# Optimization experiments

Measured on AMD Instinct MI355X. Metric: run time of the kernel, lower is better.

## Reference

```python
"""Two layers of a hybrid diffusion / flow-matching backbone over latent tokens with an un-noised context prefix.
Inputs: x (BATCH, SEQ, D_MODEL) noisy latent tokens on a GRID_W-wide latent grid; c (BATCH, D_MODEL) conditioning vector;
ctx (BATCH, CTX_LEN, D_MODEL) context tokens; c_ctx (D_MODEL,) learned context modulation vector; per-layer weights stacked on a leading DEPTH axis.
Each layer: adaLN-modulated pre-RMSNorm, ONE combined input projection whose columns are split among four parallel head groups
(differential attention, bidirectional mLSTM, bidirectional GLA, windowed GQA with sink logits) plus a SiLU gate path of the full
mixing width, concatenation over head groups, gate multiply, ONE output projection, adaLN-gated residual.
Context tokens share all layer weights, are modulated by c_ctx and read only context tokens.
Output: latent stream (BATCH, SEQ, D_MODEL).
"""
import math
import jax
import jax.numpy as jnp
from jax import lax

D_MODEL = 1024
BATCH = 2
SEQ = 8192
DEPTH = 2

GRID_W = 64
CTX_LEN = 256
D_MIX = D_MODEL
GROUP_W = D_MIX // 4
A_HEADS = 4
A_DV = GROUP_W // A_HEADS
A_DK = A_DV // 2
B_HEADS = 4
B_DH = GROUP_W // B_HEADS
CONV_W = 3
C_HEADS = 4
C_DV = GROUP_W // C_HEADS
C_DK = C_DV // 2
GLA_RANK = 16
GLA_TAU = 16.0
D_HEADS = 4
D_KV = 2
D_GROUP = D_HEADS // D_KV
D_HD = GROUP_W // D_HEADS
WINDOW = 128
BLOCK = 128
CHUNK = 64
ROPE_THETA = 10000.0
EPS = 1e-6
F32 = jnp.float32

SPLIT_SIZES = (
    A_HEADS * 2 * A_DK, A_HEADS * 2 * A_DK, A_HEADS * A_DV,
    B_HEADS * B_DH, B_HEADS * B_DH, B_HEADS * B_DH, 4 * B_HEADS, B_HEADS * B_DH,
    C_HEADS * C_DK, C_HEADS * C_DK, C_HEADS * C_DV, 2 * GLA_RANK,
    D_HEADS * D_HD, D_KV * D_HD, D_KV * D_HD,
    D_MIX,
)
N_IN = sum(SPLIT_SIZES)


def rmsnorm(x, g):
    xf = x.astype(F32)
    y = xf * lax.rsqrt(jnp.mean(xf * xf, axis=-1, keepdims=True) + EPS)
    return (y * g.astype(F32)).astype(x.dtype)


def split_cols(p):
    outs, start = [], 0
    for size in SPLIT_SIZES:
        outs.append(p[..., start:start + size])
        start += size
    return outs


def _rotate(xh, ang):
    x1, x2 = jnp.split(xh, 2, axis=-1)
    cos, sin = jnp.cos(ang), jnp.sin(ang)
    return jnp.concatenate([x1 * cos - x2 * sin, x1 * sin + x2 * cos], axis=-1)


def axial_rope(x, rows, cols):
    hd = x.shape[-1]
    nq = hd // 4
    inv = ROPE_THETA ** (-jnp.arange(nq, dtype=F32) / nq)
    shp = (x.shape[1],) + (1,) * (x.ndim - 3) + (nq,)
    ang_r = (rows.astype(F32)[:, None] * inv).reshape(shp)
    ang_c = (cols.astype(F32)[:, None] * inv).reshape(shp)
    xf = x.astype(F32)
    out = jnp.concatenate([_rotate(xf[..., :hd // 2], ang_r), _rotate(xf[..., hd // 2:], ang_c)], axis=-1)
    return out.astype(x.dtype)


def short_conv(x, w, b):
    ch = x.shape[-1]
    y = lax.conv_general_dilated(x, w.reshape(CONV_W, 1, ch).astype(x.dtype), (1,),
                                 [((CONV_W - 1) // 2, CONV_W // 2)],
                                 dimension_numbers=('NWC', 'WIO', 'NWC'), feature_group_count=ch)
    return y + b.astype(x.dtype)


def _to_chunks(a):
    bsz, nh, t = a.shape[:3]
    a = a.reshape((bsz, nh, t // CHUNK, CHUNK) + a.shape[3:])
    return jnp.moveaxis(a, 2, 0)


def chunked_scan(step, state, seqs):
    t = seqs[0].shape[2]
    state, hs = lax.scan(step, state, tuple(_to_chunks(a) for a in seqs))
    hs = jnp.moveaxis(hs, 0, 2)
    return hs.reshape(hs.shape[:2] + (t,) + hs.shape[4:]), state


def bidir(step, init, ctx_f, lat_f, ctx_b, lat_b):
    flip = lambda seqs: tuple(jnp.flip(a, 2) for a in seqs)
    hc_f, st_f = chunked_scan(step, init, ctx_f)
    hl_f, _ = chunked_scan(step, st_f, lat_f)
    hc_b, st_b = chunked_scan(step, init, flip(ctx_b))
    hl_b, _ = chunked_scan(step, st_b, flip(lat_b))
    return hl_f + jnp.flip(hl_b, 2), hc_f + jnp.flip(hc_b, 2)


def _mlstm_step(state, xs):
    cmat, nvec, m = state
    q, k, v, li, lf = xs
    ln = q.shape[2]
    tril = jnp.tril(jnp.ones((ln, ln), dtype=bool))
    b = jnp.cumsum(lf, axis=-1)
    d = jnp.where(tril, b[..., :, None] - b[..., None, :] + li[..., None, :], -jnp.inf)
    m_inter = b + m[..., None]
    m_t = jnp.maximum(m_inter, jnp.max(d, axis=-1))
    w = jnp.exp(d - m_t[..., None])
    g_inter = jnp.exp(m_inter - m_t)
    s = jnp.einsum('bhtd,bhsd->bhts', q, k) * w
    num = jnp.einsum('bhts,bhsv->bhtv', s, v) + g_inter[..., None] * jnp.einsum('bhvd,bhtd->bhtv', cmat, q)
    nq = jnp.sum(s, axis=-1) + g_inter * jnp.einsum('bhd,bhtd->bht', nvec, q)
    h = num / jnp.maximum(jnp.abs(nq), jnp.exp(-m_t))[..., None]
    b_end = b[..., -1]
    g = b_end[..., None] - b + li
    m_new = jnp.maximum(b_end + m, jnp.max(g, axis=-1))
    w_end = jnp.exp(g - m_new[..., None])
    decay = jnp.exp(b_end + m - m_new)
    cmat = decay[..., None, None] * cmat + jnp.einsum('bhs,bhsv,bhsd->bhvd', w_end, v, k)
    nvec = decay[..., None] * nvec + jnp.einsum('bhs,bhsd->bhd', w_end, k)
    return (cmat, nvec, m_new), h


def _gla_step(smat, xs):
    q, k, v, la = xs
    ln = q.shape[2]
    tril = jnp.tril(jnp.ones((ln, ln), dtype=bool))
    bc = jnp.cumsum(la, axis=2)
    inter = jnp.einsum('bhtd,bhdv->bhtv', q * jnp.exp(bc), smat)
    rel = jnp.where(tril[:, :, None], bc[:, :, :, None, :] - bc[:, :, None, :, :], -jnp.inf)
    a = jnp.einsum('bhtd,bhtsd,bhsd->bhts', q, jnp.exp(rel), k)
    o = inter + jnp.einsum('bhts,bhsv->bhtv', a, v)
    b_end = bc[:, :, -1]
    smat = jnp.exp(b_end)[..., None] * smat + jnp.einsum('bhsd,bhsv->bhdv', k * jnp.exp(b_end[:, :, None] - bc), v)
    return smat, o


def diff_attention(pl, pc, qn_g, kn_g, lam_p, subln_g, lam_init, rows, cols, with_ctx):
    (ql, kl, vl), (qc, kc, vc) = pl, pc
    bsz, t = ql.shape[:2]
    lc = qc.shape[1]

    def heads(q, k, v, n):
        q = rmsnorm(q.reshape(bsz, n, A_HEADS, 2, A_DK), qn_g)
        k = rmsnorm(k.reshape(bsz, n, A_HEADS, 2, A_DK), kn_g)
        return q, k, v.reshape(bsz, n, A_HEADS, A_DV)

    ql, kl, vl = heads(ql, kl, vl, t)
    ql = axial_rope(ql, rows, cols)
    kl = axial_rope(kl, rows, cols)
    qc, kc, vc = heads(qc, kc, vc, lc)
    lp = lam_p.astype(F32)
    lam = jnp.exp(jnp.sum(lp[0] * lp[1])) - jnp.exp(jnp.sum(lp[2] * lp[3])) + lam_init
    scale = A_DK ** -0.5

    def attend(q, k, v):
        s = jnp.einsum('bqhcd,bkhcd->bhcqk', q, k).astype(F32) * scale
        p = jax.nn.softmax(s, axis=-1)
        a = p[:, :, 0] - lam * p[:, :, 1]
        return jnp.einsum('bhqk,bkhd->bqhd', a, v.astype(F32))

    k_all = jnp.concatenate([kc, kl], axis=1)
    v_all = jnp.concatenate([vc, vl], axis=1)
    nb = t // BLOCK
    qb = jnp.moveaxis(ql.reshape(bsz, nb, BLOCK, A_HEADS, 2, A_DK), 1, 0)
    ol = lax.map(lambda qblk: attend(qblk, k_all, v_all), qb)
    ol = jnp.moveaxis(ol, 0, 1).reshape(bsz, t, A_HEADS, A_DV)

    def finish(o):
        return (rmsnorm(o, subln_g) * (1.0 - lam_init)).reshape(o.shape[0], o.shape[1], A_HEADS * A_DV)

    out_c = finish(attend(qc, kc, vc)) if with_ctx else None
    return finish(ol), out_c


def mlstm_mixer(pl, pc, conv_w, conv_b, gate_b, outn_g, with_ctx):
    def prep(q, k, v, gt, o):
        bsz, t = q.shape[:2]
        qk = jax.nn.silu(short_conv(jnp.concatenate([q, k], axis=-1), conv_w, conv_b))
        q, k = jnp.split(qk, 2, axis=-1)
        th = lambda a: a.reshape(bsz, t, B_HEADS, B_DH).transpose(0, 2, 1, 3).astype(F32)
        pre = gt.reshape(bsz, t, 4, B_HEADS).astype(F32) + gate_b.astype(F32)
        pre = pre.transpose(2, 0, 3, 1)
        base = (th(q), th(k) * B_DH ** -0.5, th(v))
        fwd = base + (pre[0], jax.nn.log_sigmoid(pre[1]))
        bwd = base + (pre[2], jax.nn.log_sigmoid(pre[3]))
        return fwd, bwd, o

    lat_f, lat_b, o_l = prep(*pl)
    ctx_f, ctx_b, o_c = prep(*pc)
    bsz = o_l.shape[0]
    init = (jnp.zeros((bsz, B_HEADS, B_DH, B_DH), F32), jnp.zeros((bsz, B_HEADS, B_DH), F32),
            jnp.zeros((bsz, B_HEADS), F32))
    hl, hc = bidir(_mlstm_step, init, ctx_f, lat_f, ctx_b, lat_b)

    def finish(h, o):
        h = rmsnorm(jnp.swapaxes(h, 1, 2), outn_g)
        return h.reshape(h.shape[0], h.shape[1], B_HEADS * B_DH) * jax.nn.sigmoid(o.astype(F32))

    out_c = finish(hc, o_c) if with_ctx else None
    return finish(hl, o_l), out_c


def gla_mixer(pl, pc, wg, bg, outn_g, with_ctx):
    def prep(q, k, v, lr):
        bsz, t = q.shape[:2]
        th = lambda a, dd: a.reshape(bsz, t, C_HEADS, dd).transpose(0, 2, 1, 3).astype(F32)
        lr = lr.reshape(bsz, t, 2, GLA_RANK).astype(F32)
        la = jax.nn.log_sigmoid(jnp.einsum('btzr,zrk->btzk', lr, wg.astype(F32)) + bg.astype(F32)) / GLA_TAU
        base = (th(q, C_DK) * C_DK ** -0.5, th(k, C_DK), th(v, C_DV))
        return base + (th(la[:, :, 0], C_DK),), base + (th(la[:, :, 1], C_DK),)

    lat_f, lat_b = prep(*pl)
    ctx_f, ctx_b = prep(*pc)
    bsz = pl[0].shape[0]
    init = jnp.zeros((bsz, C_HEADS, C_DK, C_DV), F32)
    hl, hc = bidir(_gla_step, init, ctx_f, lat_f, ctx_b, lat_b)

    def finish(h):
        h = rmsnorm(jnp.swapaxes(h, 1, 2), outn_g)
        return h.reshape(h.shape[0], h.shape[1], C_HEADS * C_DV)

    out_c = finish(hc) if with_ctx else None
    return finish(hl), out_c


def window_gqa(pl, pc, qn_g, kn_g, sink, rows, cols, with_ctx):
    (ql, kl, vl), (qc, kc, vc) = pl, pc
    bsz, t = ql.shape[:2]
    lc = qc.shape[1]
    ql = axial_rope(rmsnorm(ql.reshape(bsz, t, D_KV, D_GROUP, D_HD), qn_g), rows, cols)
    kl = axial_rope(rmsnorm(kl.reshape(bsz, t, D_KV, D_HD), kn_g), rows, cols)
    vl = vl.reshape(bsz, t, D_KV, D_HD)
    qc = rmsnorm(qc.reshape(bsz, lc, D_KV, D_GROUP, D_HD), qn_g)
    kc = rmsnorm(kc.reshape(bsz, lc, D_KV, D_HD), kn_g)
    vc = vc.reshape(bsz, lc, D_KV, D_HD)
    scale = D_HD ** -0.5
    sk = sink.astype(F32).reshape(D_KV, D_GROUP, 1, 1)
    nb = t // BLOCK
    pad = ((0, 0), (WINDOW, WINDOW), (0, 0), (0, 0))
    kb = jnp.pad(kl, pad).reshape(bsz, nb + 2, BLOCK, D_KV, D_HD)
    vb = jnp.pad(vl, pad).reshape(bsz, nb + 2, BLOCK, D_KV, D_HD)
    kw = jnp.concatenate([kb[:, :-2], kb[:, 1:-1], kb[:, 2:]], axis=2)
    vw = jnp.concatenate([vb[:, :-2], vb[:, 1:-1], vb[:, 2:]], axis=2)
    qb = ql.reshape(bsz, nb, BLOCK, D_KV, D_GROUP, D_HD)
    s_loc = jnp.einsum('bnqhgd,bnkhd->bnhgqk', qb, kw).astype(F32) * scale
    a_idx = jnp.arange(BLOCK)[:, None]
    j_idx = jnp.arange(3 * BLOCK)[None, :]
    kpos = jnp.arange(nb)[:, None, None] * BLOCK - WINDOW + j_idx[None]
    band = (j_idx - a_idx >= 0) & (j_idx - a_idx <= 2 * WINDOW)
    valid = band[None] & (kpos >= 0) & (kpos < t)
    s_loc = jnp.where(valid[None, :, None, None], s_loc, -jnp.inf)
    s_ctx = jnp.einsum('bnqhgd,bchd->bnhgqc', qb, kc).astype(F32) * scale
    logits = jnp.concatenate([s_loc, s_ctx, jnp.broadcast_to(sk, s_loc.shape[:-1] + (1,))], axis=-1)
    p = jax.nn.softmax(logits, axis=-1)
    o = (jnp.einsum('bnhgqk,bnkhd->bnqhgd', p[..., :3 * BLOCK], vw.astype(F32))
         + jnp.einsum('bnhgqc,bchd->bnqhgd', p[..., 3 * BLOCK:3 * BLOCK + lc], vc.astype(F32)))
    out_l = o.reshape(bsz, t, D_HEADS * D_HD)
    out_c = None
    if with_ctx:
        s = jnp.einsum('bqhgd,bkhd->bhgqk', qc, kc).astype(F32) * scale
        lg = jnp.concatenate([s, jnp.broadcast_to(sk, s.shape[:-1] + (1,))], axis=-1)
        pc_ = jax.nn.softmax(lg, axis=-1)
        out_c = jnp.einsum('bhgqk,bkhd->bqhgd', pc_[..., :lc], vc.astype(F32)).reshape(bsz, lc, D_HEADS * D_HD)
    return out_l, out_c


def setup_inputs(seed: int = 0) -> dict:
    key = jax.random.key(seed)
    ks = jax.random.split(key, 24)
    nrm = lambda k, shape, s: s * jax.random.normal(k, shape, F32)
    gain = lambda k, shape: 1.0 + 0.1 * jax.random.normal(k, shape, F32)
    f_bias = jnp.linspace(3.0, 6.0, B_HEADS, dtype=F32)
    zb = jnp.zeros((B_HEADS,), F32)
    gate_base = jnp.stack([zb, f_bias, zb, f_bias])
    return {
        'x': nrm(ks[0], (BATCH, SEQ, D_MODEL), 1.0),
        'c': nrm(ks[1], (BATCH, D_MODEL), 1.0),
        'ctx': nrm(ks[2], (BATCH, CTX_LEN, D_MODEL), 1.0),
        'c_ctx': nrm(ks[3], (D_MODEL,), 1.0),
        'w_mod': nrm(ks[4], (DEPTH, D_MODEL, 3 * D_MODEL), 0.5 * D_MODEL ** -0.5),
        'b_mod': nrm(ks[5], (DEPTH, 3 * D_MODEL), 0.02),
        'norm_g': gain(ks[6], (DEPTH, D_MODEL)),
        'w_in': nrm(ks[7], (DEPTH, D_MODEL, N_IN), D_MODEL ** -0.5),
        'w_out': nrm(ks[8], (DEPTH, D_MIX, D_MODEL), D_MIX ** -0.5),
        'a_qn': gain(ks[9], (DEPTH, A_DK)),
        'a_kn': gain(ks[10], (DEPTH, A_DK)),
        'a_lam': nrm(ks[11], (DEPTH, 4, A_DK), 0.1),
        'a_subln': gain(ks[12], (DEPTH, A_DV)),
        'b_conv_w': nrm(ks[13], (DEPTH, CONV_W, 2 * B_HEADS * B_DH), CONV_W ** -0.5),
        'b_conv_b': nrm(ks[14], (DEPTH, 2 * B_HEADS * B_DH), 0.02),
        'b_gate_b': gate_base + nrm(ks[15], (DEPTH, 4, B_HEADS), 0.1),
        'b_outn': gain(ks[16], (DEPTH, B_DH)),
        'c_wg': nrm(ks[17], (DEPTH, 2, GLA_RANK, C_HEADS * C_DK), GLA_RANK ** -0.5),
        'c_bg': nrm(ks[18], (DEPTH, 2, C_HEADS * C_DK), 0.1),
        'c_outn': gain(ks[19], (DEPTH, C_DV)),
        'd_qn': gain(ks[20], (DEPTH, D_HD)),
        'd_kn': gain(ks[21], (DEPTH, D_HD)),
        'd_sink': nrm(ks[22], (DEPTH, D_HEADS), 0.5),
    }


def reference(x, c, ctx, c_ctx, w_mod, b_mod, norm_g, w_in, w_out, a_qn, a_kn, a_lam, a_subln,
              b_conv_w, b_conv_b, b_gate_b, b_outn, c_wg, c_bg, c_outn, d_qn, d_kn, d_sink):
    t = x.shape[1]
    rows_n = t // GRID_W
    rows = jnp.repeat(jnp.arange(rows_n, dtype=jnp.int32), GRID_W)
    cols = jnp.tile(jnp.arange(GRID_W, dtype=jnp.int32), rows_n)
    s_lat = jax.nn.silu(c)
    s_ctx = jax.nn.silu(c_ctx)
    for l in range(DEPTH):
        with_ctx = l < DEPTH - 1
        sh, sc, gt = jnp.split(s_lat @ w_mod[l] + b_mod[l], 3, axis=-1)
        sh_c, sc_c, gt_c = jnp.split(s_ctx @ w_mod[l] + b_mod[l], 3, axis=-1)
        hx = rmsnorm(x, norm_g[l]) * (1.0 + sc[:, None]) + sh[:, None]
        hc = rmsnorm(ctx, norm_g[l]) * (1.0 + sc_c) + sh_c
        px = split_cols(hx @ w_in[l])
        pcx = split_cols(hc @ w_in[l])
        lam_init = 0.8 - 0.6 * math.exp(-0.3 * l)
        a_l, a_c = diff_attention(px[0:3], pcx[0:3], a_qn[l], a_kn[l], a_lam[l], a_subln[l], lam_init,
                                  rows, cols, with_ctx)
        b_l, b_c = mlstm_mixer(px[3:8], pcx[3:8], b_conv_w[l], b_conv_b[l], b_gate_b[l], b_outn[l], with_ctx)
        c_l, c_c = gla_mixer(px[8:12], pcx[8:12], c_wg[l], c_bg[l], c_outn[l], with_ctx)
        d_l, d_c = window_gqa(px[12:15], pcx[12:15], d_qn[l], d_kn[l], d_sink[l], rows, cols, with_ctx)
        y = jnp.concatenate([a_l, b_l, c_l, d_l], axis=-1).astype(x.dtype) * jax.nn.silu(px[15])
        x = x + gt[:, None] * (y @ w_out[l])
        if with_ctx:
            yc = jnp.concatenate([a_c, b_c, c_c, d_c], axis=-1).astype(ctx.dtype) * jax.nn.silu(pcx[15])
            ctx = ctx + gt_c * (yc @ w_out[l])
    return x
```

## Files before the change

### kernel.hip

```cpp
#include <hip/hip_runtime.h>
#include <hip/hip_cooperative_groups.h>
#include <cstdio>
#include <cstdint>
namespace cg = cooperative_groups;
#define DUP_MASK 0
namespace pg8 {
#define PG8_LAS __attribute__((address_space(3)))
typedef unsigned short bf16_t;
typedef short bf16x8 __attribute__((ext_vector_type(8)));
typedef float f32x4 __attribute__((ext_vector_type(4)));
typedef unsigned u32x4 __attribute__((ext_vector_type(4)));
constexpr int BM = 256, BK = 64, HALF = 128, HTB = HALF * BK * 2  , STAGE_BYTES = 8 * HTB, NXCD = 8, WGM = 8;

__host__ __device__ __forceinline__ int lds_byte(int r, int c) { const int st = (r >> 4) * 2 + (c >> 5), rr = r & 15, cc = c & 31, ob = rr * 64 + cc * 2; return st * 1024 + (ob ^ (((ob >> 9) & 1) << 5)); }
__host__ __device__ __forceinline__ void stage_rc(int b, int& R, int& C) { const int st = b / 1024, sb = b % 1024, swz = sb ^ (((sb >> 9) & 1) << 5); R = (st >> 1) * 16 + swz / 64; C = (st & 1) * 32 + (swz % 64) / 2; }
__host__ __device__ __forceinline__ int perm32(int rho) { const int n = rho >> 4, i = rho & 15; return 8 * (i >> 2) + 4 * n + (i & 3); }

struct Unit { int pm, pn; };
struct Gemm { const bf16_t* A; const bf16_t* Bt; int M, N, K; };

struct StaticOrder {
    int nM, nN, nwg, G, c;
    __host__ __device__ void init(int M, int N, int G_, int c_) { nM = M / BM; nN = N / BM; nwg = nM * nN; G = G_; c = c_; }
    __host__ __device__ bool next(int i, Unit& u) const {
        const long L = (long)i * G + c; if (L >= nwg) return false;
        int wgid = (int)L; { const int q = nwg / NXCD, r = nwg % NXCD, xcd = wgid % NXCD, off = wgid / NXCD; wgid = (xcd < r ? xcd * (q + 1) : r * (q + 1) + (xcd - r) * q) + off; }
        const int nig = WGM * nN, gid = wgid / nig, fm = gid * WGM, gsz = (nM - fm) < WGM ? (nM - fm) : WGM;
        u.pm = fm + ((wgid % nig) % gsz); u.pn = (wgid % nig) / gsz; return true;
    }
    __device__ __forceinline__ void a_ready(const Unit&) const {}
    __device__ __forceinline__ void done(const Unit&) const {}
};

__device__ __forceinline__ unsigned cvt_pk_bf16(float lo, float hi) { unsigned r; asm volatile("v_cvt_pk_bf16_f32 %0, %1, %2" : "=v"(r) : "v"(lo), "v"(hi)); return r; }
typedef float f32x2 __attribute__((ext_vector_type(2)));
template <class Epi, class Sched, bool ALIGN_EPI = false, bool SP2 = false>
__device__ __forceinline__ void gemm_phase(PG8_LAS unsigned char* lds, const Gemm g, const Sched& S, const Epi& E) {
    int tid_ = threadIdx.x; asm volatile("" : "+v"(tid_)); const int tid = tid_, wid = __builtin_amdgcn_readfirstlane(tid >> 6), lane = tid & 63, wr = wid >> 2, wc = wid & 3, fr = lane & 15, fq = lane >> 4;
    const int K = g.K, nt = K / BK;
    unsigned voffA[2], voffB[2];
#pragma unroll
    for (int i = 0; i < 2; ++i) { int R, C; stage_rc(tid * 16 + i * 8192, R, C); const int Rb = Epi::PERM ? ((R & ~31) + perm32(R & 31)) : R;
        voffA[i] = (unsigned)(R * K + C) * 2u; voffB[i] = (unsigned)(Rb * K + C) * 2u; }
    const size_t kstep = (size_t)(BK * 2);
    const size_t hstep = (size_t)HALF * K * 2;
    const size_t tstep = 2 * hstep;
    const unsigned ldsw = (unsigned)wid * 1024u;
    const int aoff = lds_byte(wr * 64 + fr, fq * 8), boff = lds_byte(wc * 32 + fr, fq * 8);
#define PG8_SA(b, h) (((b) * 2 + (h)) * HTB)
#define PG8_SB(b, h) ((4 + (b) * 2 + (h)) * HTB)
#define PG8_STAGE(bufoff, gbase, voff) do { _Pragma("unroll") for (int _i = 0; _i < 2; ++_i) \
        __builtin_amdgcn_global_load_lds((const unsigned*)((const char*)(gbase) + (voff)[_i]), (PG8_LAS unsigned*)(lds + (bufoff) + ldsw + _i * 8192), 16, 0, 0); } while (0)
#define PG8_LDA(dst, b, h) do { _Pragma("unroll") for (int m = 0; m < 4; ++m) _Pragma("unroll") for (int k = 0; k < 2; ++k) dst[m][k] = *(const PG8_LAS bf16x8*)(lds + PG8_SA(b, h) + aoff + m * 2048 + k * 1024); } while (0)
#define PG8_LDB(dst, b, h) do { _Pragma("unroll") for (int n = 0; n < 2; ++n) _Pragma("unroll") for (int k = 0; k < 2; ++k) dst[n][k] = *(const PG8_LAS bf16x8*)(lds + PG8_SB(b, h) + boff + n * 2048 + k * 1024); } while (0)
#define PG8_MMA(ai, bj, At, Bt) do { __builtin_amdgcn_s_setprio(1); _Pragma("unroll") for (int m = 0; m < 4; ++m) _Pragma("unroll") for (int n = 0; n < 2; ++n) _Pragma("unroll") for (int k = 0; k < 2; ++k) \
        acc[ai][bj][m][n] = __builtin_amdgcn_mfma_f32_16x16x32_bf16(Bt[n][k], At[m][k], acc[ai][bj][m][n], 0, 0, 0); __builtin_amdgcn_s_setprio(0); } while (0)
#define PG8_WAIT_V(n) asm volatile("s_waitcnt vmcnt(" #n ")" ::: "memory")
#define PG8_WAIT_L(n) asm volatile("s_waitcnt lgkmcnt(" #n ")" ::: "memory")
#define PG8_BAR __builtin_amdgcn_s_barrier()
#define PG8_SCHED __builtin_amdgcn_sched_barrier(0)
    Unit cur, nxt; int ui = 0;
    if (!S.next(0, cur)) return;
    f32x4 acc[2][2][4][2];
#pragma unroll
    for (int a = 0; a < 2; ++a)
#pragma unroll
        for (int b = 0; b < 2; ++b)
#pragma unroll
            for (int m = 0; m < 4; ++m)
#pragma unroll
                for (int n = 0; n < 2; ++n) acc[a][b][m][n] = (f32x4){0.f, 0.f, 0.f, 0.f};
    bf16x8 At[4][2], B0[2][2], B1[2][2];
    const char* cA = (const char*)g.A + (size_t)cur.pm * tstep; const char* cB = (const char*)g.Bt + (size_t)cur.pn * tstep;
    S.a_ready(cur);
    if constexpr (SP2) {
        PG8_STAGE(PG8_SB(0, 0), cB, voffB); PG8_STAGE(PG8_SB(0, 1), cB + hstep, voffB); PG8_STAGE(PG8_SA(0, 0), cA, voffA); PG8_STAGE(PG8_SA(0, 1), cA + hstep, voffA);
        if (wr == 1) PG8_BAR;
        PG8_WAIT_V(2); PG8_BAR;
        PG8_STAGE(PG8_SB(1, 0), cB + kstep, voffB); PG8_STAGE(PG8_SA(1, 0), cA + kstep, voffA); PG8_STAGE(PG8_SB(1, 1), cB + hstep + kstep, voffB);
        PG8_WAIT_V(6); PG8_BAR;
    } else {
        PG8_STAGE(PG8_SB(0, 0), cB, voffB); PG8_STAGE(PG8_SA(0, 0), cA, voffA); PG8_STAGE(PG8_SB(0, 1), cB + hstep, voffB); PG8_STAGE(PG8_SA(0, 1), cA + hstep, voffA);
        if (wr == 1) PG8_BAR;
        PG8_WAIT_V(4); PG8_BAR;
        PG8_STAGE(PG8_SB(1, 0), cB + kstep, voffB); PG8_STAGE(PG8_SA(1, 0), cA + kstep, voffA); PG8_STAGE(PG8_SB(1, 1), cB + hstep + kstep, voffB);
        PG8_WAIT_V(6); PG8_BAR;
    }
    for (;;) {
        const bool has_next = S.next(ui + 1, nxt);
        const char* nA = has_next ? (const char*)g.A + (size_t)nxt.pm * tstep : cA; const char* nB = has_next ? (const char*)g.Bt + (size_t)nxt.pn * tstep : cB;
        for (int t = 0; t < nt; t += 2) {
            const bool last = (t == nt - 2);
            const char* a1 = cA + (size_t)(t + 1) * kstep;
            const char* a2 = last ? nA : cA + (size_t)(t + 2) * kstep; const char* b2 = last ? nB : cB + (size_t)(t + 2) * kstep;
            const char* a3 = a2 + kstep; const char* b3 = b2 + kstep;
            if (last && has_next) S.a_ready(nxt);
            if constexpr (SP2) {
            PG8_LDB(B0, 0, 0); PG8_LDB(B1, 0, 1); PG8_SCHED; PG8_LDA(At, 0, 0); PG8_STAGE(PG8_SA(1, 1), a1 + hstep, voffA);
            PG8_WAIT_V(8); PG8_WAIT_L(0); PG8_BAR; PG8_MMA(0, 0, At, B0); PG8_MMA(0, 1, At, B1); PG8_BAR; PG8_SCHED;
            PG8_LDA(At, 0, 1); PG8_STAGE(PG8_SB(0, 0), b2, voffB); PG8_STAGE(PG8_SB(0, 1), b2 + hstep, voffB); PG8_STAGE(PG8_SA(0, 0), a2, voffA);
            PG8_WAIT_V(8); PG8_WAIT_L(0); PG8_BAR; PG8_MMA(1, 0, At, B0); PG8_MMA(1, 1, At, B1); PG8_BAR; PG8_SCHED;
            PG8_LDB(B0, 1, 0); PG8_LDB(B1, 1, 1); PG8_SCHED; PG8_LDA(At, 1, 0); PG8_STAGE(PG8_SA(0, 1), a2 + hstep, voffA);
            PG8_WAIT_V(8); PG8_WAIT_L(0); PG8_BAR; PG8_MMA(0, 0, At, B0); PG8_MMA(0, 1, At, B1); PG8_BAR; PG8_SCHED;
            PG8_LDA(At, 1, 1); PG8_STAGE(PG8_SB(1, 0), b3, voffB); PG8_STAGE(PG8_SB(1, 1), b3 + hstep, voffB); PG8_STAGE(PG8_SA(1, 0), a3, voffA);
            PG8_WAIT_V(8); PG8_WAIT_L(0); PG8_BAR; PG8_MMA(1, 0, At, B0); PG8_MMA(1, 1, At, B1); PG8_BAR; PG8_SCHED;
            } else {
            PG8_LDB(B0, 0, 0); PG8_SCHED; PG8_LDA(At, 0, 0); PG8_STAGE(PG8_SA(1, 1), a1 + hstep, voffA);
            PG8_WAIT_L(8); PG8_BAR; PG8_WAIT_L(0); PG8_MMA(0, 0, At, B0); PG8_BAR; PG8_SCHED;
            PG8_LDB(B1, 0, 1); PG8_STAGE(PG8_SB(0, 0), b2, voffB);
            PG8_BAR; PG8_WAIT_L(0); PG8_MMA(0, 1, At, B1); PG8_BAR;
            PG8_LDA(At, 0, 1); PG8_STAGE(PG8_SA(0, 0), a2, voffA);
            PG8_BAR; PG8_WAIT_L(0); PG8_MMA(1, 0, At, B0); PG8_BAR; PG8_SCHED;
            PG8_STAGE(PG8_SB(0, 1), b2 + hstep, voffB);
            PG8_WAIT_V(6); PG8_BAR; PG8_MMA(1, 1, At, B1); PG8_BAR;
            PG8_LDB(B0, 1, 0); PG8_SCHED; PG8_LDA(At, 1, 0); PG8_STAGE(PG8_SA(0, 1), a2 + hstep, voffA);
            PG8_WAIT_L(8); PG8_BAR; PG8_WAIT_L(0); PG8_MMA(0, 0, At, B0); PG8_BAR; PG8_SCHED;
            PG8_LDB(B1, 1, 1); PG8_STAGE(PG8_SB(1, 0), b3, voffB);
            PG8_BAR; PG8_WAIT_L(0); PG8_MMA(0, 1, At, B1); PG8_BAR;
            PG8_LDA(At, 1, 1); PG8_STAGE(PG8_SA(1, 0), a3, voffA);
            PG8_BAR; PG8_WAIT_L(0); PG8_MMA(1, 0, At, B0); PG8_BAR; PG8_SCHED;
            PG8_STAGE(PG8_SB(1, 1), b3 + hstep, voffB);
            PG8_WAIT_V(6); PG8_BAR; PG8_MMA(1, 1, At, B1); PG8_BAR;
            }
        }
        if constexpr (ALIGN_EPI) { if (wr == 0) PG8_BAR; }
        if constexpr (!Epi::AFTER_DRAIN) { E(acc, cur, wr, wc, fr, fq); S.done(cur); }
        if (!has_next) break;
#pragma unroll
        for (int a = 0; a < 2; ++a)
#pragma unroll
            for (int b = 0; b < 2; ++b)
#pragma unroll
                for (int m = 0; m < 4; ++m)
#pragma unroll
                    for (int n = 0; n < 2; ++n) acc[a][b][m][n] = (f32x4){0.f, 0.f, 0.f, 0.f};
        cur = nxt; cA = nA; cB = nB; ++ui;
        if constexpr (ALIGN_EPI) { if (wr == 1) PG8_BAR; }
    }
    PG8_WAIT_V(0);
    if constexpr (!ALIGN_EPI) { if (wr == 0) PG8_BAR; }
    PG8_BAR;
    if constexpr (Epi::AFTER_DRAIN) { E.fused(acc, cur, wr, wc, fr, fq, lds, wid, lane); S.done(cur); }
#undef PG8_SA
#undef PG8_SB
#undef PG8_STAGE
#undef PG8_LDA
#undef PG8_LDB
#undef PG8_MMA
#undef PG8_WAIT_V
#undef PG8_WAIT_L
#undef PG8_BAR
#undef PG8_SCHED
}
}

#define DI __device__ __forceinline__
typedef unsigned short bf16;
typedef short bf16x8 __attribute__((ext_vector_type(8)));
typedef float f32x4 __attribute__((ext_vector_type(4)));
typedef float f32x16 __attribute__((ext_vector_type(16)));
typedef unsigned u32x4 __attribute__((ext_vector_type(4)));
typedef unsigned u32x2 __attribute__((ext_vector_type(2)));
typedef __bf16 bf16x2_t __attribute__((ext_vector_type(2)));
typedef float f32x2_t __attribute__((ext_vector_type(2)));
#define MFMA32(a, b, c) __builtin_amdgcn_mfma_f32_32x32x16_bf16((a), (b), (c), 0, 0, 0)

constexpr int NB = 2, T = 8192, LC = 256, TK = 8448, M = NB * TK, D = 1024, NSRC = 3888, NP = 4096, NCH = 132;
constexpr float EPS = 1e-6f, LOG2E = 1.4426950408889634f;
constexpr int LDS_BYTES = 147456;

constexpr size_t MiB = 1u << 20;
constexpr size_t S8 = (size_t)M * 256 * 2, S4 = S8 / 2;
constexpr size_t WS_ARGS = 512 * 1024;
constexpr size_t WS_MODV = 1 * MiB, WS_TABA = WS_MODV + 131072, WS_TABD = WS_TABA + 8192, WS_MISC = WS_TABD + 16384;
constexpr size_t WS_WIN = 2 * MiB, WS_WOUT = 18 * MiB, WS_CTX = 22 * MiB, WS_HXY = 24 * MiB;
constexpr size_t WS_QA = 57 * MiB, WS_KA = WS_QA + S8, WS_VAT = WS_KA + S8, WS_QB = WS_VAT + S8, WS_KB = WS_QB + S8, WS_VBT = WS_KB + S8, WS_OB = WS_VBT + S8;
constexpr size_t WS_QC = WS_OB + S8, WS_KC = WS_QC + S4, WS_VCT = WS_KC + S4, WS_QD = WS_VCT + S8, WS_KD = WS_QD + S8, WS_VDT = WS_KD + S4, WS_GATE = WS_VDT + S4;
constexpr size_t WS_SMALL = WS_GATE + 4 * S8;
constexpr size_t WS_CST = 184 * MiB, WS_NST = 217 * MiB, WS_SSC = WS_NST + 768 * 1024, WS_SST = 218 * MiB, WS_GD = WS_SST + (size_t)16 * NCH * 2048 * 4;
static_assert(WS_SMALL + (size_t)M * 48 * 4 <= WS_CST, "ws map");
static_assert(WS_CST + (size_t)16 * NCH * 4096 * 4 <= WS_NST, "ws map");
static_assert(WS_GD + (size_t)16 * NCH * 32 * 4 <= 256 * MiB, "ws map");

DI unsigned pk(float lo, float hi) { f32x2_t v = {lo, hi}; bf16x2_t b = __builtin_convertvector(v, bf16x2_t); return __builtin_bit_cast(unsigned, b); }
DI bf16 f2b(float x) { return (bf16)(pk(x, 0.f) & 0xffffu); }
DI float b2f(bf16 x) { return __uint_as_float((unsigned)x << 16); }
DI float bfe(const u32x4& v, int e) { const unsigned w = v[e >> 1]; return __uint_as_float((e & 1) ? (w & 0xffff0000u) : (w << 16)); }
DI float bfe2(const u32x2& v, int e) { const unsigned w = v[e >> 1]; return __uint_as_float((e & 1) ? (w & 0xffff0000u) : (w << 16)); }
DI void st8(bf16* p, const float* v) { u32x4 w; w.x = pk(v[0], v[1]); w.y = pk(v[2], v[3]); w.z = pk(v[4], v[5]); w.w = pk(v[6], v[7]); *(u32x4*)p = w; }
DI void st8g(bf16* p, const float* v) { u32x4 w; w.x = pk(v[0], v[1]); w.y = pk(v[2], v[3]); w.z = pk(v[4], v[5]); w.w = pk(v[6], v[7]); *(__attribute__((address_space(1))) u32x4*)p = w; }
DI void st8t(bf16* p, const float* v) {
#pragma unroll
    for (int e = 0; e < 8; ++e) p[(size_t)e * TK] = f2b(v[e]); }
DI float sigmoid_(float x) { return 1.f / (1.f + __expf(-x)); }
DI float silu_(float x) { return x * sigmoid_(x); }
DI float logsigmoid_(float x) { return fminf(x, 0.f) - log1pf(expf(-fabsf(x))); }
DI int crow(int r, int hi) { return (r & 3) + 8 * (r >> 2) + 4 * hi; }
DI float wave_sum(float v) {
#pragma unroll
    for (int o = 1; o < 64; o <<= 1) v += __shfl_xor(v, o);
    return v; }
DI void getv(const f32x4& a, const f32x4& b, float* v) { v[0] = a[0]; v[1] = a[1]; v[2] = a[2]; v[3] = a[3]; v[4] = b[0]; v[5] = b[1]; v[6] = b[2]; v[7] = b[3]; }
DI bf16x8 ldfrag(const bf16* X, int ld, int r0, int k0, int lane) { return *(const bf16x8*)(X + (r0 + (lane & 31)) * ld + k0 + 8 * (lane >> 5)); }

DI int otid() { int t = threadIdx.x; asm volatile("" : "+v"(t)); return t; }
template <class T> DI T ldg(const T* p) { return *(const __attribute__((address_space(1))) T*)p; }
template <class T> DI void stg(T* p, const T& v) { *(__attribute__((address_space(1))) T*)p = v; }
struct Args { const float* in[23]; float* out; unsigned char* ws; };

DI int srccol(int n) {
    const int tile = n >> 8, p = n & 255;
    if (tile < 6) return n;
    if (tile == 6) return 1552 + p;
    if (tile == 7) return 1808 + p;
    if (tile == 8) return 2064 + p;
    if (tile == 9 || tile == 10) {
        const int hh = (p >> 5) & 3, d = ((p >> 7) << 5) + (p & 31);
        if (tile == 9) return 2352 + hh * 64 + d;
        return hh < 2 ? 2608 + hh * 64 + d : 2736 + (hh - 2) * 64 + d;
    }
    if (tile < 15) return 2864 + (n - 11 * 256);
    if (p < 16) return 1536 + p;
    if (p < 48) return 2320 + (p - 16);
    return -1;
}

DI void transpose_item(const float* W, int Nsrc, bool perm, bf16* WT, int K, int item, int nblk, float* scr, int lane) {
    const int kb = item / nblk, nb = item - kb * nblk, k0 = 64 * kb, n0 = 32 * nb;
    const int n = n0 + (lane & 31); const int sc = perm ? srccol(n) : n;
#pragma unroll 8
    for (int i = 0; i < 32; ++i) { const int kk = 2 * i + (lane >> 5); scr[kk * 33 + (lane & 31)] = sc >= 0 ? W[(size_t)(k0 + kk) * Nsrc + sc] : 0.f; }
    asm volatile("s_waitcnt lgkmcnt(0)" ::: "memory");
    const int c = lane & 7;
#pragma unroll
    for (int j = 0; j < 4; ++j) { const int nn = (lane >> 3) + 8 * j; const float* s = scr + (8 * c) * 33 + nn;
        u32x4 o; o.x = pk(s[0 * 33], s[1 * 33]); o.y = pk(s[2 * 33], s[3 * 33]); o.z = pk(s[4 * 33], s[5 * 33]); o.w = pk(s[6 * 33], s[7 * 33]);
        *(u32x4*)(WT + (size_t)(n0 + nn) * K + k0 + 8 * c) = o; }
    asm volatile("s_waitcnt lgkmcnt(0)" ::: "memory");
}

DI void a_head(float* v, const float* gn, bool rope, const float* tab, int fq, float scale) {
    float ss = 0.f;
#pragma unroll
    for (int e = 0; e < 8; ++e) ss += v[e] * v[e];
    ss += __shfl_xor(ss, 16); ss += __shfl_xor(ss, 32);
    const float rinv = rsqrtf(ss * (1.f / 32.f) + EPS);
#pragma unroll
    for (int e = 0; e < 8; ++e) v[e] *= rinv * gn[e];
    if (rope) {
        const f32x4 ca = *(const f32x4*)tab, cb = *(const f32x4*)(tab + 4), sa = *(const f32x4*)(tab + 8), sb = *(const f32x4*)(tab + 12);
        float c[8], sn[8]; getv(ca, cb, c); getv(sa, sb, sn);
#pragma unroll
        for (int e = 0; e < 8; ++e) { const float p = __shfl_xor(v[e], 16); v[e] = (fq & 1) ? (p * sn[e] + v[e] * c[e]) : (v[e] * c[e] - p * sn[e]); }
    }
#pragma unroll
    for (int e = 0; e < 8; ++e) v[e] *= scale;
}
DI void d_head(float* v0, float* v1, const float* g0, const float* g1, bool rope, const float* tabr, const float* tabc, int fq, float scale) {
    float ss = 0.f;
#pragma unroll
    for (int e = 0; e < 8; ++e) ss += v0[e] * v0[e] + v1[e] * v1[e];
    ss += __shfl_xor(ss, 16); ss += __shfl_xor(ss, 32);
    const float rinv = rsqrtf(ss * (1.f / 64.f) + EPS);
#pragma unroll
    for (int e = 0; e < 8; ++e) { v0[e] *= rinv * g0[e]; v1[e] *= rinv * g1[e]; }
    if (rope) {
        const int fi = 8 * (fq & 1);
        { const f32x4 ca = *(const f32x4*)(tabr + fi), cb = *(const f32x4*)(tabr + fi + 4), sa = *(const f32x4*)(tabr + 16 + fi), sb = *(const f32x4*)(tabr + 16 + fi + 4);
          float c[8], sn[8]; getv(ca, cb, c); getv(sa, sb, sn);
#pragma unroll
          for (int e = 0; e < 8; ++e) { const float p0 = __shfl_xor(v0[e], 32); v0[e] = (fq >= 2) ? (p0 * sn[e] + v0[e] * c[e]) : (v0[e] * c[e] - p0 * sn[e]); } }
        asm volatile("" ::: "memory");
        { const f32x4 ca = *(const f32x4*)(tabc + fi), cb = *(const f32x4*)(tabc + fi + 4), sa = *(const f32x4*)(tabc + 16 + fi), sb = *(const f32x4*)(tabc + 16 + fi + 4);
          float c[8], sn[8]; getv(ca, cb, c); getv(sa, sb, sn);
#pragma unroll
          for (int e = 0; e < 8; ++e) { const float p1 = __shfl_xor(v1[e], 32); v1[e] = (fq >= 2) ? (p1 * sn[e] + v1[e] * c[e]) : (v1[e] * c[e] - p1 * sn[e]); } }
    }
#pragma unroll
    for (int e = 0; e < 8; ++e) { v0[e] *= scale; v1[e] *= scale; }
}

struct EpiIn {
    static constexpr bool PERM = true, AFTER_DRAIN = false;
    unsigned char* ws; int l;
    DI void operator()(const pg8::f32x4 (&acc)[2][2][4][2], const pg8::Unit& u, int wr, int wc, int fr_, int fq_) const {
        int fr = fr_, fq = fq_; asm volatile("" : "+v"(fr), "+v"(fq));
        const int b = u.pm >= 33 ? 1 : 0, pmi = u.pm - 33 * b; const bool is_ctx = (pmi == 0);
        const int j00 = pmi * 256 + wr * 64 + fr, pn = u.pn;
        const float* tabA = (const float*)(ws + WS_TABA); const float* tabD = (const float*)(ws + WS_TABD);
        const float* const* IN = (const float* const*)(ws + WS_ARGS);
#define ROWS_BEGIN _Pragma("unroll") for (int ai = 0; ai < 2; ++ai) _Pragma("unroll") for (int m = 0; m < 4; ++m) { \
        float v0[8], v1[8]; getv(acc[ai][0][m][0], acc[ai][0][m][1], v0); getv(acc[ai][1][m][0], acc[ai][1][m][1], v1); \
        const int j = j00 + ai * 128 + m * 16; const size_t mrow = (size_t)b * TK + j; const int t = is_ctx ? 0 : j - LC; (void)mrow; (void)t;
#define ROWS_END asm volatile("" ::: "memory"); }
        if (pn == 0 || pn == 1) {
            const float* gsrc = IN[pn == 0 ? 9 : 10] + l * 32 + 8 * fq;
            const float scale = pn == 0 ? 0.17677669529663687f * LOG2E : 1.f;
            bf16* dstb = (bf16*)(ws + (pn == 0 ? WS_QA : WS_KA));
            ROWS_BEGIN
                const float* tab = tabA + ((fq < 2) ? (t >> 6) : (t & 63)) * 16;
                float gn[8]; getv(*(const f32x4*)gsrc, *(const f32x4*)(gsrc + 4), gn);
                a_head(v0, gn, !is_ctx, tab, fq, scale); a_head(v1, gn, !is_ctx, tab, fq, scale);
                { const int gi = wc, h = gi >> 1, c = gi & 1; st8(dstb + (((b * 4 + h) * TK + j) * 64 + c * 32 + 8 * fq), v0); }
                { const int gi = 4 + wc, h = gi >> 1, c = gi & 1; st8(dstb + (((b * 4 + h) * TK + j) * 64 + c * 32 + 8 * fq), v1); }
            ROWS_END
        } else if (pn == 2 || pn == 5 || pn == 8) {
            bf16* dstb = (bf16*)(ws + (pn == 2 ? WS_VAT : (pn == 5 ? WS_VBT : WS_VCT)));
            const int dv0 = (wc & 1) * 32 + 8 * fq;
            ROWS_BEGIN
                st8t(dstb + ((size_t)(b * 4 + (wc >> 1)) * 64 + dv0) * TK + j, v0);
                st8t(dstb + ((size_t)(b * 4 + 2 + (wc >> 1)) * 64 + dv0) * TK + j, v1);
            ROWS_END
        } else if (pn == 3 || pn == 4 || pn == 6) {
            bf16* dstb = (bf16*)(ws + (pn == 3 ? WS_QB : (pn == 4 ? WS_KB : WS_OB)));
            const int c0 = wc * 32 + 8 * fq;
            ROWS_BEGIN
                if (pn == 6) {
#pragma unroll
                    for (int e = 0; e < 8; ++e) { v0[e] = sigmoid_(v0[e]); v1[e] = sigmoid_(v1[e]); } }
                st8(dstb + mrow * 256 + c0, v0); st8(dstb + mrow * 256 + 128 + c0, v1);
            ROWS_END
        } else if (pn == 7) {
            bf16* dq = (bf16*)(ws + WS_QC); bf16* dk = (bf16*)(ws + WS_KC); const int c0 = wc * 32 + 8 * fq;
            ROWS_BEGIN
#pragma unroll
                for (int e = 0; e < 8; ++e) v0[e] *= 0.17677669529663687f;
                st8(dq + mrow * 128 + c0, v0); st8(dk + mrow * 128 + c0, v1);
            ROWS_END
        } else if (pn == 9) {
            bf16* dstb = (bf16*)(ws + WS_QD); const float* d_qn = IN[20] + l * 64;
            ROWS_BEGIN
                float g0[8], g1[8]; getv(*(const f32x4*)(d_qn + 8 * fq), *(const f32x4*)(d_qn + 8 * fq + 4), g0); getv(*(const f32x4*)(d_qn + 32 + 8 * fq), *(const f32x4*)(d_qn + 36 + 8 * fq), g1);
                d_head(v0, v1, g0, g1, !is_ctx, tabD + (t >> 6) * 32, tabD + (t & 63) * 32, fq, 0.125f * LOG2E);
                bf16* p = dstb + ((((b * 2 + (wc >> 1)) * 2 + (wc & 1)) * TK + j) * 64 + 8 * fq);
                st8(p, v0); st8(p + 32, v1);
            ROWS_END
        } else if (pn == 10) {
            if (wc < 2) {
                bf16* dstb = (bf16*)(ws + WS_KD); const float* d_kn = IN[21] + l * 64;
                ROWS_BEGIN
                    float g0[8], g1[8]; getv(*(const f32x4*)(d_kn + 8 * fq), *(const f32x4*)(d_kn + 8 * fq + 4), g0); getv(*(const f32x4*)(d_kn + 32 + 8 * fq), *(const f32x4*)(d_kn + 36 + 8 * fq), g1);
                    d_head(v0, v1, g0, g1, !is_ctx, tabD + (t >> 6) * 32, tabD + (t & 63) * 32, fq, 1.f);
                    bf16* p = dstb + (((b * 2 + wc) * TK + j) * 64 + 8 * fq);
                    st8(p, v0); st8(p + 32, v1);
                ROWS_END
            } else {
                bf16* dstb = (bf16*)(ws + WS_VDT);
                ROWS_BEGIN
                    bf16* p = dstb + ((size_t)(b * 2 + (wc - 2)) * 64 + 8 * fq) * TK + j;
                    st8t(p, v0); st8t(p + (size_t)32 * TK, v1);
                ROWS_END
            }
        } else if (pn < 15) {
            bf16* dstb = (bf16*)(ws + WS_GATE); const int c0 = (pn - 11) * 256 + wc * 32 + 8 * fq;
            ROWS_BEGIN
#pragma unroll
                for (int e = 0; e < 8; ++e) { v0[e] = silu_(v0[e]); v1[e] = silu_(v1[e]); }
                st8(dstb + mrow * 1024 + c0, v0); st8(dstb + mrow * 1024 + 128 + c0, v1);
            ROWS_END
        } else {
            float* dstb = (float*)(ws + WS_SMALL); const int p0 = wc * 32 + 8 * fq; const float* gate_b = IN[15] + l * 16;
            if (p0 < 48) {
                ROWS_BEGIN
                    if (p0 < 16) {
#pragma unroll
                        for (int e = 0; e < 8; ++e) { const int p = p0 + e, type = p >> 2; float x = v0[e] + gate_b[p]; if (type & 1) x = logsigmoid_(x); v0[e] = x; } }
                    float* o = dstb + mrow * 48 + p0;
                    *(f32x4*)o = (f32x4){v0[0], v0[1], v0[2], v0[3]}; *(f32x4*)(o + 4) = (f32x4){v0[4], v0[5], v0[6], v0[7]};
                ROWS_END
            }
        }
    }
};

struct EpiOut {
    static constexpr bool PERM = true, AFTER_DRAIN = false;
    const float* xsrc; const float* csrc; float* xdst; float* cdst; const float* modv;
    DI void operator()(const pg8::f32x4 (&acc)[2][2][4][2], const pg8::Unit& u, int wr, int wc, int fr_, int fq_) const {
        int fr = fr_, fq = fq_; asm volatile("" : "+v"(fr), "+v"(fq));
        const int b = u.pm >= 33 ? 1 : 0, pmi = u.pm - 33 * b; const bool is_ctx = (pmi == 0);
        const int j00 = pmi * 256 + wr * 64 + fr, col0 = u.pn * 256 + wc * 32 + 8 * fq;
        const float* gt = modv + (is_ctx ? 2 : b) * 3072 + 2048 + col0;
        f32x4 g[2][2];
#pragma unroll
        for (int bj = 0; bj < 2; ++bj) { g[bj][0] = *(const f32x4*)(gt + bj * 128); g[bj][1] = *(const f32x4*)(gt + bj * 128 + 4); }
#pragma unroll
        for (int ai = 0; ai < 2; ++ai)
#pragma unroll
            for (int m = 0; m < 4; ++m) {
                const int j = j00 + ai * 128 + m * 16;
                const size_t off = (is_ctx ? (size_t)(b * LC + j) : (size_t)(b * T + j - LC)) * D + col0;
                const float* s = (is_ctx ? csrc : xsrc) + off; float* d = (is_ctx ? cdst : xdst) + off;
#pragma unroll
                for (int bj = 0; bj < 2; ++bj) {
                    const f32x4 r0 = *(const f32x4*)(s + bj * 128), r1 = *(const f32x4*)(s + bj * 128 + 4);
                    *(f32x4*)(d + bj * 128) = r0 + g[bj][0] * acc[ai][bj][m][0];
                    *(f32x4*)(d + bj * 128 + 4) = r1 + g[bj][1] * acc[ai][bj][m][1];
                }
            }
    }
};
struct LatOrder {
    pg8::StaticOrder so;
    DI bool next(int i, pg8::Unit& u) const { if (!so.next(i, u)) return false; u.pm += 1 + (u.pm >= 32 ? 1 : 0); return true; }
    DI void a_ready(const pg8::Unit&) const {}
    DI void done(const pg8::Unit&) const {}
};

constexpr int KS_LD = 72, VS_LD = 68, KS_BYTES = 64 * KS_LD * 2, VS_BYTES = 64 * VS_LD * 2;
template <int MODE>
DI void attn_core(unsigned char* lds, const bf16* qrow, const bf16* Kb, const bf16* Vt, int n1, int js, int nt, int qpos, float negM,
                  f32x16 (&O)[MODE == 0 ? 2 : 1][2], float (&lsum)[MODE == 0 ? 2 : 1]) {
    constexpr int NC = MODE == 0 ? 2 : 1, KS = MODE == 0 ? 2 : 4;
    const int tid = otid(), lane = tid & 63, l32 = lane & 31, hi = lane >> 5;
    bf16* Ksm = (bf16*)lds; bf16* Vsm = (bf16*)(lds + 2 * KS_BYTES);
    bf16x8 qf[NC][KS];
#pragma unroll
    for (int c = 0; c < NC; ++c)
#pragma unroll
        for (int ks = 0; ks < KS; ++ks) qf[c][ks] = ldg((const bf16x8*)(qrow + c * (KS * 16) + 16 * ks + 8 * hi));
#pragma unroll
    for (int c = 0; c < NC; ++c) { lsum[c] = 0.f;
#pragma unroll
        for (int d = 0; d < 2; ++d)
#pragma unroll
            for (int i = 0; i < 16; ++i) O[c][d][i] = 0.f; }
    const int lr = tid >> 3, lc = (tid & 7) * 8;
    f32x16 CNEG;
#pragma unroll
    for (int i = 0; i < 16; ++i) CNEG[i] = negM;
    asm volatile("" : "+v"(CNEG));
    u32x4 kreg, vreg;
    { const int j0 = (0 < n1) ? 0 : js;
      kreg = ldg((const u32x4*)(Kb + (size_t)(j0 + lr) * 64 + lc)); vreg = ldg((const u32x4*)(Vt + (size_t)lr * TK + j0 + lc));
      *(u32x4*)(Ksm + lr * KS_LD + lc) = kreg; *(u32x2*)(Vsm + lr * VS_LD + lc) = (u32x2){vreg.x, vreg.y}; *(u32x2*)(Vsm + lr * VS_LD + lc + 4) = (u32x2){vreg.z, vreg.w}; }
    __syncthreads();
    for (int it = 0; it < nt; ++it) {
        const int buf = it & 1; const int j0 = (it < n1) ? 64 * it : js + 64 * (it - n1);
        const bool more = (it + 1 < nt);
        if (more) { const int jn = (it + 1 < n1) ? 64 * (it + 1) : js + 64 * (it + 1 - n1);
            kreg = ldg((const u32x4*)(Kb + (size_t)(jn + lr) * 64 + lc)); vreg = ldg((const u32x4*)(Vt + (size_t)lr * TK + jn + lc)); }
        const bf16* Kc = Ksm + buf * (64 * KS_LD); const bf16* Vc = Vsm + buf * (64 * VS_LD);
        const bool masked = (MODE == 1) && (it >= n1);
#pragma unroll
        for (int kb = 0; kb < 2; ++kb) {
            bf16x8 pf[NC][2];
#pragma unroll
            for (int c = 0; c < NC; ++c) {
                f32x16 S;
#pragma unroll
                for (int ks = 0; ks < KS; ++ks) { const bf16x8 a = *(const bf16x8*)(Kc + (32 * kb + l32) * KS_LD + c * (KS * 16) + 16 * ks + 8 * hi); S = MFMA32(a, qf[c][ks], ks == 0 ? CNEG : S); }
                float p[16];
#pragma unroll
                for (int i = 0; i < 16; ++i) p[i] = __builtin_amdgcn_exp2f(S[i]);
                if (MODE == 1) { if (masked) { const int kp0 = j0 - LC + 32 * kb + 4 * hi - qpos;
#pragma unroll
                    for (int i = 0; i < 16; ++i) { const int dlt = kp0 + (i & 3) + 8 * (i >> 2); p[i] = (dlt >= -128 && dlt <= 128) ? p[i] : 0.f; } } }
                float ps = 0.f;
#pragma unroll
                for (int i = 0; i < 16; ++i) ps += p[i];
                lsum[c] += ps;
#pragma unroll
                for (int s = 0; s < 2; ++s) { u32x4 w; w.x = pk(p[8 * s], p[8 * s + 1]); w.y = pk(p[8 * s + 2], p[8 * s + 3]); w.z = pk(p[8 * s + 4], p[8 * s + 5]); w.w = pk(p[8 * s + 6], p[8 * s + 7]); pf[c][s] = __builtin_bit_cast(bf16x8, w); }
            }
#pragma unroll
            for (int dvb = 0; dvb < 2; ++dvb)
#pragma unroll
                for (int s = 0; s < 2; ++s) {
                    const bf16* vp = Vc + (32 * dvb + l32) * VS_LD + 32 * kb + 16 * s + 4 * hi;
                    const u32x2 lo = *(const u32x2*)vp, hh = *(const u32x2*)(vp + 8);
                    const bf16x8 va = __builtin_bit_cast(bf16x8, (u32x4){lo.x, lo.y, hh.x, hh.y});
#pragma unroll
                    for (int c = 0; c < NC; ++c) O[c][dvb] = MFMA32(va, pf[c][s], O[c][dvb]);
                }
        }
        if (more) { bf16* Kn = Ksm + (buf ^ 1) * (64 * KS_LD); bf16* Vn = Vsm + (buf ^ 1) * (64 * VS_LD);
            *(u32x4*)(Kn + lr * KS_LD + lc) = kreg; *(u32x2*)(Vn + lr * VS_LD + lc) = (u32x2){vreg.x, vreg.y}; *(u32x2*)(Vn + lr * VS_LD + lc + 4) = (u32x2){vreg.z, vreg.w}; }
        __syncthreads();
    }
}

DI void attnA_unit(unsigned char* lds, unsigned char* ws, int u, const float* subln, const float* misc) {
    const int tid = otid(), lane = tid & 63, wave = tid >> 6, l32 = lane & 31, hi = lane >> 5;
    int bh, jq0, nt;
    if (u < 256) { bh = u & 7; jq0 = LC + 256 * (u >> 3); nt = TK / 64; } else { bh = u - 256; jq0 = 0; nt = LC / 64; }
    const int b = bh >> 2, h = bh & 3, jq = jq0 + 32 * wave + l32;
    const bf16* qrow = (const bf16*)(ws + WS_QA) + ((size_t)bh * TK + jq) * 64;
    const bf16* Kb = (const bf16*)(ws + WS_KA) + (size_t)bh * TK * 64;
    const bf16* Vt = (const bf16*)(ws + WS_VAT) + (size_t)bh * 64 * TK;
    f32x16 O[2][2]; float lsum[2];
    attn_core<0>(lds, qrow, Kb, Vt, nt, 0, nt, 0, -misc[2], O, lsum);
    const float lam = misc[0], lam_init = misc[1];
    const float l0 = lsum[0] + __shfl_xor(lsum[0], 32), l1 = lsum[1] + __shfl_xor(lsum[1], 32);
    const float i0 = 1.f / l0, i1 = lam / l1;
    float ss = 0.f;
#pragma unroll
    for (int d = 0; d < 2; ++d)
#pragma unroll
        for (int i = 0; i < 16; ++i) { const float a = O[0][d][i] * i0 - O[1][d][i] * i1; O[0][d][i] = a; ss += a * a; }
    ss += __shfl_xor(ss, 32);
    const float rinv = rsqrtf(ss * (1.f / 64.f) + EPS) * (1.f - lam_init);
    const size_t mrow = (size_t)b * TK + jq;
    const bf16* gate = (const bf16*)(ws + WS_GATE) + mrow * 1024 + h * 64;
    bf16* y = (bf16*)(ws + WS_HXY) + mrow * 1024 + h * 64;
#pragma unroll
    for (int d = 0; d < 2; ++d)
#pragma unroll
        for (int g = 0; g < 4; ++g) {
            const int dv = 32 * d + 8 * g + 4 * hi;
            const u32x2 gg = ldg((const u32x2*)(gate + dv)); const f32x4 sb = ldg((const f32x4*)(subln + dv));
            u32x2 o; o.x = pk(O[0][d][4 * g] * rinv * sb[0] * bfe2(gg, 0), O[0][d][4 * g + 1] * rinv * sb[1] * bfe2(gg, 1));
            o.y = pk(O[0][d][4 * g + 2] * rinv * sb[2] * bfe2(gg, 2), O[0][d][4 * g + 3] * rinv * sb[3] * bfe2(gg, 3));
            stg((u32x2*)(y + dv), o);
        }
}

DI void attnD_unit(unsigned char* lds, unsigned char* ws, int u, const float* sink, const float* misc) {
    const int tid = otid(), lane = tid & 63, wave = tid >> 6, l32 = lane & 31, hi = lane >> 5;
    int b, kv, jq0, n1 = LC / 64, js = 0, nt = LC / 64, qpos = 0;
    if (u < 256) { const int x = u & 7; b = x >> 2; kv = (x >> 1) & 1; const int qblk = (x & 1) * 32 + (u >> 3), q0 = qblk * 128;
        jq0 = LC + q0; const int p0 = q0 - 128 < 0 ? 0 : q0 - 128, p1 = q0 + 256 > T ? T : q0 + 256; js = LC + p0; nt = n1 + (p1 - p0) / 64; qpos = q0 + 32 * (wave & 3) + l32; }
    else { const int x = u - 256; b = x >> 2; kv = (x >> 1) & 1; jq0 = 128 * (x & 1); }
    const int g = wave >> 2, jq = jq0 + 32 * (wave & 3) + l32;
    const bf16* qrow = (const bf16*)(ws + WS_QD) + ((size_t)((b * 2 + kv) * 2 + g) * TK + jq) * 64;
    const bf16* Kb = (const bf16*)(ws + WS_KD) + (size_t)(b * 2 + kv) * TK * 64;
    const bf16* Vt = (const bf16*)(ws + WS_VDT) + (size_t)(b * 2 + kv) * 64 * TK;
    f32x16 O[1][2]; float lsum[1];
    attn_core<1>(lds, qrow, Kb, Vt, n1, js, nt, qpos, -misc[3], O, lsum);
    const float l = lsum[0] + __shfl_xor(lsum[0], 32) + __builtin_amdgcn_exp2f(sink[kv * 2 + g] * LOG2E - misc[3]);
    const float inv = 1.f / l;
    const size_t mrow = (size_t)b * TK + jq; const int hc = 768 + (kv * 2 + g) * 64;
    const bf16* gate = (const bf16*)(ws + WS_GATE) + mrow * 1024 + hc;
    bf16* y = (bf16*)(ws + WS_HXY) + mrow * 1024 + hc;
#pragma unroll
    for (int d = 0; d < 2; ++d)
#pragma unroll
        for (int gq = 0; gq < 4; ++gq) {
            const int dv = 32 * d + 8 * gq + 4 * hi;
            const u32x2 gg = ldg((const u32x2*)(gate + dv));
            u32x2 o; o.x = pk(O[0][d][4 * gq] * inv * bfe2(gg, 0), O[0][d][4 * gq + 1] * inv * bfe2(gg, 1));
            o.y = pk(O[0][d][4 * gq + 2] * inv * bfe2(gg, 2), O[0][d][4 * gq + 3] * inv * bfe2(gg, 3));
            stg((u32x2*)(y + dv), o);
        }
}

DI int ord_cidx(int dir, int step) { return dir == 0 ? step : (step < 4 ? 3 - step : 135 - step); }
constexpr int LD64 = 72, LD32 = 40, HLD = 68;

struct ScanPtrs { float *CST, *NST, *SB, *SG, *SM, *SST, *GD; };
DI ScanPtrs scan_ptrs(unsigned char* ws) { ScanPtrs p; p.CST = (float*)(ws + WS_CST); p.NST = (float*)(ws + WS_NST); p.SB = (float*)(ws + WS_SSC); p.SG = p.SB + 16 * NCH; p.SM = p.SG + 16 * NCH;
    p.SST = (float*)(ws + WS_SST); p.GD = (float*)(ws + WS_GD); return p; }


DI float wscan_add(float v, int lane, bool rev) {
#pragma unroll
    for (int off = 1; off < 64; off <<= 1) { const float t = rev ? __shfl_down(v, off) : __shfl_up(v, off); const bool ok = rev ? (lane + off < 64) : (lane >= off); v += ok ? t : 0.f; }
    return v; }
DI float wscan_max(float v, int lane, bool rev) {
#pragma unroll
    for (int off = 1; off < 64; off <<= 1) { const float t = rev ? __shfl_down(v, off) : __shfl_up(v, off); const bool ok = rev ? (lane + off < 64) : (lane >= off); v = ok ? fmaxf(v, t) : v; }
    return v; }
DI float wave_max(float v) {
#pragma unroll
    for (int o = 1; o < 64; o <<= 1) v = fmaxf(v, __shfl_xor(v, o));
    return v; }

DI void conv8r(const u32x4& pv, const u32x4& c, const u32x4& nv, const float* w  , const float* cb, float mul, float* o) {
    float w0[8], w1[8], w2[8], bb[8];
    getv(ldg((const f32x4*)w), ldg((const f32x4*)(w + 4)), w0); getv(ldg((const f32x4*)(w + 512)), ldg((const f32x4*)(w + 516)), w1);
    getv(ldg((const f32x4*)(w + 1024)), ldg((const f32x4*)(w + 1028)), w2); getv(ldg((const f32x4*)cb), ldg((const f32x4*)(cb + 4)), bb);
#pragma unroll
    for (int e = 0; e < 8; ++e) { const float y = w0[e] * bfe(pv, e) + w1[e] * bfe(c, e) + w2[e] * bfe(nv, e) + bb[e]; o[e] = silu_(y) * mul; }
}
DI void load3(const bf16* p, bool hasp, bool hasn, u32x4& pv, u32x4& c, u32x4& nv) {
    c = ldg((const u32x4*)p); pv = (u32x4){0u, 0u, 0u, 0u}; nv = pv;
    if (hasp) pv = ldg((const u32x4*)(p - 256));
    if (hasn) nv = ldg((const u32x4*)(p + 256));
}

struct MaPre { float lf, li; u32x4 kp, kc, kn, vraw; };
DI MaPre mlstm_a_load(unsigned char* ws, int tsk) {
    const int bh = tsk / NCH, cidx = tsk - bh * NCH, b = bh >> 2, h = bh & 3, tid = otid();
    const size_t m0 = (size_t)b * TK + cidx * 64; MaPre p; p.lf = 0.f; p.li = 0.f;
    if (tid < 128) { const int dir = tid >> 6, s = tid & 63; const float* sm = (const float*)(ws + WS_SMALL) + (m0 + s) * 48; p.lf = ldg(sm + (2 * dir + 1) * 4 + h); p.li = ldg(sm + (2 * dir) * 4 + h); }
    const int s = tid >> 3, d0 = (tid & 7) * 8;
    const bool hasp = (s > 0) || (cidx != 0 && cidx != 4), hasn = (s < 63) || (cidx != 3 && cidx != NCH - 1);
    load3((const bf16*)(ws + WS_KB) + (m0 + s) * 256 + h * 64 + d0, hasp, hasn, p.kp, p.kc, p.kn);
    p.vraw = ldg((const u32x4*)((const bf16*)(ws + WS_VBT) + ((size_t)bh * 64 + s) * TK + cidx * 64 + d0));
    return p;
}
DI void mlstm_a_run(unsigned char* lds, unsigned char* ws, int tsk, const MaPre& p, const float* conv_w, const float* conv_b) {
    const int bh = tsk / NCH, cidx = tsk - bh * NCH, h = bh & 3;
    const int tid = otid(), lane = tid & 63, wave = tid >> 6; const ScanPtrs sp = scan_ptrs(ws);
    bf16* KT = (bf16*)lds; bf16* VW = (bf16*)(lds + 9216); float* WE = (float*)(lds + 27648);
    if (wave < 2) { const int dir = wave; const float tot = wave_sum(p.lf), pre = wscan_add(p.lf, lane, false);
        const float g = (dir == 0 ? tot - pre : pre - p.lf) + p.li; const float G = wave_max(g);
        WE[dir * 64 + lane] = expf(g - G);
        if (lane == 0) { stg(sp.SB + (bh * 2 + dir) * NCH + cidx, tot); stg(sp.SG + (bh * 2 + dir) * NCH + cidx, G); } }
    { const int s = tid >> 3, d0 = (tid & 7) * 8; float kv[8];
      conv8r(p.kp, p.kc, p.kn, conv_w + 256 + h * 64 + d0, conv_b + 256 + h * 64 + d0, 0.125f, kv);
#pragma unroll
      for (int e = 0; e < 8; ++e) KT[(d0 + e) * LD64 + s] = f2b(kv[e]); }
    __syncthreads();
    { const int v = tid >> 3, s0 = (tid & 7) * 8;
#pragma unroll
      for (int dir = 0; dir < 2; ++dir) { float o[8];
#pragma unroll
          for (int e = 0; e < 8; ++e) o[e] = bfe(p.vraw, e) * WE[dir * 64 + s0 + e];
          st8(VW + dir * (64 * LD64) + v * LD64 + s0, o); } }
    { const int o = tid >> 2, part = tid & 3, dir = o >> 6, d = o & 63; float a = 0.f;
#pragma unroll
      for (int q = 0; q < 16; ++q) { const int s = part * 16 + q; a += WE[dir * 64 + s] * b2f(KT[d * LD64 + s]); }
      a += __shfl_xor(a, 1); a += __shfl_xor(a, 2);
      if (part == 0) stg(sp.NST + ((size_t)(bh * 2 + dir) * NCH + cidx) * 64 + d, a); }
    __syncthreads();
    { const int dir = wave >> 2, tr = (wave >> 1) & 1, tc = wave & 1, l32 = lane & 31, hi = lane >> 5;
      f32x16 acc;
#pragma unroll
      for (int i = 0; i < 16; ++i) acc[i] = 0.f;
#pragma unroll
      for (int ks = 0; ks < 4; ++ks) acc = MFMA32(ldfrag(VW + dir * (64 * LD64), LD64, 32 * tr, 16 * ks, lane), ldfrag(KT, LD64, 32 * tc, 16 * ks, lane), acc);
      float* dst = sp.CST + ((size_t)(bh * 2 + dir) * NCH + cidx) * 4096;
#pragma unroll
      for (int i = 0; i < 16; ++i) stg(dst + (32 * tr + crow(i, hi)) * 64 + 32 * tc + l32, acc[i]); }
    __syncthreads();
}

struct GlPre { f32x4 lr[4]; u32x4 kraw, qraw, vraw; };
DI GlPre gla_load(unsigned char* ws, int tsk, bool need_q) {
    const int bh = tsk / NCH, cidx = tsk - bh * NCH, b = bh >> 2, h = bh & 3, tid = otid(), lane = tid & 63, wave = tid >> 6, z = wave >> 2, dg = wave & 3;
    const size_t m0 = (size_t)b * TK + cidx * 64; GlPre p;
    const float* sm = (const float*)(ws + WS_SMALL) + (m0 + lane) * 48 + 16 + z * 16;
#pragma unroll
    for (int q = 0; q < 4; ++q) p.lr[q] = ldg((const f32x4*)(sm + 4 * q));
    p.kraw = ldg((const u32x4*)((const bf16*)(ws + WS_KC) + (m0 + lane) * 128 + h * 32 + dg * 8));
    p.qraw = (u32x4){0u, 0u, 0u, 0u}; if (need_q) p.qraw = ldg((const u32x4*)((const bf16*)(ws + WS_QC) + (m0 + lane) * 128 + h * 32 + dg * 8));
    p.vraw = ldg((const u32x4*)((const bf16*)(ws + WS_VCT) + ((size_t)bh * 64 + (tid >> 3)) * TK + cidx * 64 + (tid & 7) * 8));
    return p;
}
DI void gla_bc(const GlPre& p, int h, int z, int dg, int lane, const float* wg, const float* bg, float* bc) {
    const float* wgp = wg + (z * 16) * 128 + h * 32 + dg * 8;
#pragma unroll
    for (int e = 0; e < 8; ++e) bc[e] = bg[z * 128 + h * 32 + dg * 8 + e];
#pragma unroll
    for (int r = 0; r < 16; ++r) { const float lr = p.lr[r >> 2][r & 3];
#pragma unroll
        for (int e = 0; e < 8; ++e) bc[e] += lr * wgp[r * 128 + e]; }
#pragma unroll
    for (int e = 0; e < 8; ++e) bc[e] = wscan_add((fminf(bc[e], 0.f) - __logf(1.f + __expf(-fabsf(bc[e])))) * (1.f / 16.f), lane, z == 1);
}
DI void gla_a_run(unsigned char* lds, unsigned char* ws, int tsk, const GlPre& p, const float* wg, const float* bg) {
    const int bh = tsk / NCH, cidx = tsk - bh * NCH, h = bh & 3;
    const int tid = otid(), lane = tid & 63, wave = __builtin_amdgcn_readfirstlane(tid >> 6), z = wave >> 2, dg = wave & 3; const ScanPtrs sp = scan_ptrs(ws);
    bf16* KH = (bf16*)lds; bf16* VT = (bf16*)(lds + 9216);
    float bc[8]; gla_bc(p, h, z, dg, lane, wg, bg, bc);
#pragma unroll
    for (int e = 0; e < 8; ++e) { const float bend = __shfl(bc[e], z == 0 ? 63 : 0);
        KH[z * (32 * LD64) + (dg * 8 + e) * LD64 + lane] = f2b(bfe(p.kraw, e) * expf(bend - bc[e]));
        if (lane == 0) stg(sp.GD + ((size_t)(bh * 2 + z) * NCH + cidx) * 32 + dg * 8 + e, expf(bend)); }
    *(u32x4*)(VT + (tid >> 3) * LD64 + (tid & 7) * 8) = p.vraw;
    __syncthreads();
    if (wave < 4) { const int zz = wave >> 1, vc = wave & 1, l32 = lane & 31, hi = lane >> 5;
      f32x16 acc;
#pragma unroll
      for (int i = 0; i < 16; ++i) acc[i] = 0.f;
#pragma unroll
      for (int ks = 0; ks < 4; ++ks) acc = MFMA32(ldfrag(KH + zz * (32 * LD64), LD64, 0, 16 * ks, lane), ldfrag(VT, LD64, 32 * vc, 16 * ks, lane), acc);
      float* dst = sp.SST + ((size_t)(bh * 2 + zz) * NCH + cidx) * 2048;
#pragma unroll
      for (int i = 0; i < 16; ++i) stg(dst + crow(i, hi) * 64 + 32 * vc + l32, acc[i]); }
    __syncthreads();
}
DI void scan_b(unsigned char* lds, unsigned char* ws, int t) {
    const int tid = otid(); const ScanPtrs sp = scan_ptrs(ws);
    float* DEC = (float*)lds; float* SCL = DEC + 256; float* XA = SCL + 256; float* XB = XA + 256; float* GS = XB + 256; float* BS = GS + 256; float* GDs = (float*)lds;
    if (t < 144) {
        const int scan = t < 128 ? (t >> 3) : (t - 128), dir = scan & 1;
        float bv = 0.f, gv = 0.f;
        if (tid < 132) { const int cidx = ord_cidx(dir, tid); bv = ldg(sp.SB + scan * NCH + cidx); gv = ldg(sp.SG + scan * NCH + cidx); }
        if (tid < 256) { XA[tid] = bv; BS[tid] = bv; GS[tid] = gv; }
        __syncthreads();
        for (int off = 1; off < 256; off <<= 1) { float v = 0.f; if (tid < 256 && tid >= off) v = XA[tid - off]; __syncthreads(); if (tid < 256) XA[tid] += v; __syncthreads(); }
        if (tid < 256) XB[tid] = tid < 132 ? GS[tid] - XA[tid] : -INFINITY;
        __syncthreads();
        for (int off = 1; off < 256; off <<= 1) { float v = -INFINITY; if (tid < 256 && tid >= off) v = XB[tid - off]; __syncthreads(); if (tid < 256) XB[tid] = fmaxf(XB[tid], v); __syncthreads(); }
        if (tid < 132) {
            const float m0 = tid == 0 ? 0.f : XA[tid - 1] + fmaxf(0.f, XB[tid - 1]);
            const float m1 = XA[tid] + fmaxf(0.f, XB[tid]);
            DEC[tid] = expf(BS[tid] + m0 - m1); SCL[tid] = expf(GS[tid] - m1);
            if (t >= 128) stg(sp.SM + scan * NCH + ord_cidx(dir, tid), m0);
        }
        __syncthreads();
        if (t < 128 || tid < 64) {
            const int stride = t < 128 ? 4096 : 64;
            float* buf = (t < 128 ? sp.CST + (size_t)scan * NCH * 4096 + (t & 7) * 512 : sp.NST + (size_t)scan * NCH * 64) + tid;
            float run = 0.f;
            for (int s0 = 0; s0 < 132; s0 += 33) { float dl[33];
#pragma unroll
                for (int u = 0; u < 33; ++u) dl[u] = ldg(buf + (size_t)ord_cidx(dir, s0 + u) * stride);
#pragma unroll
                for (int u = 0; u < 33; ++u) { stg(buf + (size_t)ord_cidx(dir, s0 + u) * stride, run); run = DEC[s0 + u] * run + SCL[s0 + u] * dl[u]; } }
        }
        __syncthreads();
    } else {
        const int scan = (t - 144) >> 2, dir = scan & 1, elem = ((t - 144) & 3) * 512 + tid, d = elem >> 6;
        for (int idx = tid; idx < 132 * 32; idx += 512) GDs[idx] = ldg(sp.GD + ((size_t)scan * NCH + ord_cidx(dir, idx >> 5)) * 32 + (idx & 31));
        __syncthreads();
        float* buf = sp.SST + (size_t)scan * NCH * 2048 + elem; float run = 0.f;
        for (int s0 = 0; s0 < 132; s0 += 33) { float dl[33];
#pragma unroll
            for (int u = 0; u < 33; ++u) dl[u] = ldg(buf + (size_t)ord_cidx(dir, s0 + u) * 2048);
#pragma unroll
            for (int u = 0; u < 33; ++u) { stg(buf + (size_t)ord_cidx(dir, s0 + u) * 2048, run); run = GDs[(s0 + u) * 32 + d] * run + dl[u]; } }
        __syncthreads();
    }
}

DI void chunk_finish(const float* H, unsigned char* ws, size_t m0, int colbase, int h, const float* outn, bool use_o, const u32x4& gg, const u32x4& og) {
    const int tid = otid(), t = tid >> 3, v8 = (tid & 7) * 8;
    float hs[8]; float ss = 0.f;
#pragma unroll
    for (int e = 0; e < 8; ++e) { hs[e] = H[t * HLD + v8 + e] + H[64 * HLD + t * HLD + v8 + e]; ss += hs[e] * hs[e]; }
    ss += __shfl_xor(ss, 1); ss += __shfl_xor(ss, 2); ss += __shfl_xor(ss, 4);
    const float rinv = rsqrtf(ss * (1.f / 64.f) + EPS);
    const size_t mrow = m0 + t;
    float o[8];
#pragma unroll
    for (int e = 0; e < 8; ++e) { float x = hs[e] * rinv * ldg(outn + v8 + e) * bfe(gg, e); if (use_o) x *= bfe(og, e); o[e] = x; }
    st8g((bf16*)(ws + WS_HXY) + mrow * 1024 + colbase + h * 64 + v8, o);
}

struct McPre { float lf, li, nl, mp; u32x4 qp, qc, qn, kp, kc, kn, vraw, gg, og; f32x4 c[2][2]; };
DI McPre mlstm_c_load(unsigned char* ws, int tsk) {
    const int bh = tsk / NCH, cidx = tsk - bh * NCH, b = bh >> 2, h = bh & 3, tid = otid();
    const size_t m0 = (size_t)b * TK + cidx * 64; const ScanPtrs sp = scan_ptrs(ws); McPre p; p.lf = 0.f; p.li = 0.f; p.nl = 0.f; p.mp = 0.f;
    if (tid < 128) { const int dir = tid >> 6, s = tid & 63; const float* sm = (const float*)(ws + WS_SMALL) + (m0 + s) * 48; p.lf = ldg(sm + (2 * dir + 1) * 4 + h); p.li = ldg(sm + (2 * dir) * 4 + h);
        p.nl = ldg(sp.NST + ((size_t)(bh * 2 + dir) * NCH + cidx) * 64 + s); p.mp = ldg(sp.SM + (bh * 2 + dir) * NCH + cidx); }
    const int s = tid >> 3, d0 = (tid & 7) * 8;
    const bool hasp = (s > 0) || (cidx != 0 && cidx != 4), hasn = (s < 63) || (cidx != 3 && cidx != NCH - 1);
    load3((const bf16*)(ws + WS_QB) + (m0 + s) * 256 + h * 64 + d0, hasp, hasn, p.qp, p.qc, p.qn);
    load3((const bf16*)(ws + WS_KB) + (m0 + s) * 256 + h * 64 + d0, hasp, hasn, p.kp, p.kc, p.kn);
    p.vraw = ldg((const u32x4*)((const bf16*)(ws + WS_VBT) + ((size_t)bh * 64 + s) * TK + cidx * 64 + d0));
#pragma unroll
    for (int dir = 0; dir < 2; ++dir) { const float* src = sp.CST + ((size_t)(bh * 2 + dir) * NCH + cidx) * 4096 + s * 64 + d0; p.c[dir][0] = ldg((const f32x4*)src); p.c[dir][1] = ldg((const f32x4*)(src + 4)); }
    p.gg = ldg((const u32x4*)((const bf16*)(ws + WS_GATE) + (m0 + s) * 1024 + 256 + h * 64 + d0));
    p.og = ldg((const u32x4*)((const bf16*)(ws + WS_OB) + (m0 + s) * 256 + h * 64 + d0));
    return p;
}
DI void mlstm_c_run(unsigned char* lds, unsigned char* ws, int tsk, const McPre& p, const float* conv_w, const float* conv_b, const float* outn) {
    const int bh = tsk / NCH, cidx = tsk - bh * NCH, b = bh >> 2, h = bh & 3;
    const int tid = otid(), lane = tid & 63, wave = tid >> 6, l32 = lane & 31, hi = lane >> 5;
    const size_t m0 = (size_t)b * TK + cidx * 64;
    bf16* QS = (bf16*)lds; bf16* KSm = (bf16*)(lds + 9216); bf16* VT = (bf16*)(lds + 18432); bf16* CB = (bf16*)(lds + 27648); bf16* PL = (bf16*)(lds + 46080);
    float* H = (float*)(lds + 64512); float* AA = (float*)(lds + 99328); float* MU = AA + 128; float* GI = MU + 128; float* EN = GI + 128;
    float* NQ = EN + 128; float* RS = NQ + 128; float* NL = RS + 256;
    if (wave < 2) { const int dir = wave; const bool rev = dir == 1;
        const float bcum = wscan_add(p.lf, lane, rev), a = p.li - bcum, cm = wscan_max(a, lane, rev), mu = fmaxf(p.mp, cm);
        AA[dir * 64 + lane] = a; MU[dir * 64 + lane] = mu; GI[dir * 64 + lane] = expf(p.mp - mu); EN[dir * 64 + lane] = expf(-bcum - mu); NL[dir * 64 + lane] = p.nl; }
    { const int s = tid >> 3, d0 = (tid & 7) * 8; float qv[8], kv[8];
      conv8r(p.qp, p.qc, p.qn, conv_w + h * 64 + d0, conv_b + h * 64 + d0, 1.f, qv);
      conv8r(p.kp, p.kc, p.kn, conv_w + 256 + h * 64 + d0, conv_b + 256 + h * 64 + d0, 0.125f, kv);
      st8(QS + s * LD64 + d0, qv); st8(KSm + s * LD64 + d0, kv);
      *(u32x4*)(VT + s * LD64 + d0) = p.vraw;
#pragma unroll
      for (int dir = 0; dir < 2; ++dir) { float cv[8]; getv(p.c[dir][0], p.c[dir][1], cv); st8(CB + dir * (64 * LD64) + s * LD64 + d0, cv); } }
    __syncthreads();
    { const int o = tid >> 2, part = tid & 3, dir = o >> 6, t = o & 63; float a = 0.f;
#pragma unroll
      for (int q = 0; q < 16; ++q) { const int d = part * 16 + q; a += NL[dir * 64 + d] * b2f(QS[t * LD64 + d]); }
      a += __shfl_xor(a, 1); a += __shfl_xor(a, 2);
      if (part == 0) NQ[dir * 64 + t] = a; }
    { const int dir = wave >> 2, tr = (wave >> 1) & 1, tc = wave & 1;
      f32x16 S;
#pragma unroll
      for (int i = 0; i < 16; ++i) S[i] = 0.f;
#pragma unroll
      for (int ks = 0; ks < 4; ++ks) S = MFMA32(ldfrag(KSm, LD64, 32 * tr, 16 * ks, lane), ldfrag(QS, LD64, 32 * tc, 16 * ks, lane), S);
      const int t = 32 * tc + l32; const float mu = MU[dir * 64 + t]; float rs = 0.f;
#pragma unroll
      for (int g = 0; g < 4; ++g) { float pw[4];
#pragma unroll
          for (int e = 0; e < 4; ++e) { const int s = 32 * tr + 8 * g + 4 * hi + e; const bool ok = dir == 0 ? (s <= t) : (s >= t);
              pw[e] = ok ? S[4 * g + e] * __expf(AA[dir * 64 + s] - mu) : 0.f; rs += pw[e]; }
          *(u32x2*)(PL + dir * (64 * LD64) + t * LD64 + 32 * tr + 8 * g + 4 * hi) = (u32x2){pk(pw[0], pw[1]), pk(pw[2], pw[3])}; }
      rs += __shfl_xor(rs, 32);
      if (hi == 0) RS[(dir * 2 + tr) * 64 + t] = rs; }
    __syncthreads();
    { const int dir = wave >> 2, vr = (wave >> 1) & 1, tc = wave & 1;
      f32x16 aP, aC;
#pragma unroll
      for (int i = 0; i < 16; ++i) { aP[i] = 0.f; aC[i] = 0.f; }
#pragma unroll
      for (int ks = 0; ks < 4; ++ks) { aP = MFMA32(ldfrag(VT, LD64, 32 * vr, 16 * ks, lane), ldfrag(PL + dir * (64 * LD64), LD64, 32 * tc, 16 * ks, lane), aP);
          aC = MFMA32(ldfrag(CB + dir * (64 * LD64), LD64, 32 * vr, 16 * ks, lane), ldfrag(QS, LD64, 32 * tc, 16 * ks, lane), aC); }
      const int t = 32 * tc + l32; const float gi = GI[dir * 64 + t];
      const float nq = RS[(dir * 2) * 64 + t] + RS[(dir * 2 + 1) * 64 + t] + gi * NQ[dir * 64 + t];
      const float inv = 1.f / fmaxf(fabsf(nq), EN[dir * 64 + t]);
#pragma unroll
      for (int i = 0; i < 16; ++i) H[dir * (64 * HLD) + t * HLD + 32 * vr + crow(i, hi)] = (aP[i] + gi * aC[i]) * inv; }
    __syncthreads();
    chunk_finish(H, ws, m0, 256, h, outn, true, p.gg, p.og);
    __syncthreads();
}

struct GcPre { GlPre g; u32x4 gg; float st[2][4]; };
DI GcPre gla_c_load(unsigned char* ws, int tsk) {
    const int bh = tsk / NCH, cidx = tsk - bh * NCH, b = bh >> 2, h = bh & 3, tid = otid(); const ScanPtrs sp = scan_ptrs(ws);
    const size_t m0 = (size_t)b * TK + cidx * 64; GcPre p; p.g = gla_load(ws, tsk, true);
    p.gg = ldg((const u32x4*)((const bf16*)(ws + WS_GATE) + (m0 + (tid >> 3)) * 1024 + 512 + h * 64 + (tid & 7) * 8));
#pragma unroll
    for (int z = 0; z < 2; ++z) { const float* src = sp.SST + ((size_t)(bh * 2 + z) * NCH + cidx) * 2048;
#pragma unroll
        for (int it = 0; it < 4; ++it) p.st[z][it] = ldg(src + tid + 512 * it); }
    return p;
}
DI void gla_c_run(unsigned char* lds, unsigned char* ws, int tsk, const GcPre& p, const float* wg, const float* bg, const float* outn) {
    const int bh = tsk / NCH, cidx = tsk - bh * NCH, b = bh >> 2, h = bh & 3;
    const int tid = otid(), lane = tid & 63, wave = tid >> 6, l32 = lane & 31, hi = lane >> 5;
    const size_t m0 = (size_t)b * TK + cidx * 64;
    bf16* QT = (bf16*)lds; bf16* KT2 = (bf16*)(lds + 10240); bf16* QH = (bf16*)(lds + 20480); bf16* VT = (bf16*)(lds + 30720);
    bf16* ST = (bf16*)(lds + 39936); bf16* PL = (bf16*)(lds + 50176); float* H = (float*)(lds + 68608);
    { const int wu = __builtin_amdgcn_readfirstlane(wave), z = wu >> 2, dg = wu & 3; float bc[8]; gla_bc(p.g, h, z, dg, lane, wg, bg, bc);
      float q1[8], k1[8], q2[8];
#pragma unroll
      for (int e = 0; e < 8; ++e) { const float rf = __shfl(bc[e], 32); const float qv = bfe(p.g.qraw, e);
          q1[e] = qv * __expf(bc[e] - rf); k1[e] = bfe(p.g.kraw, e) * __expf(rf - bc[e]); q2[e] = qv * __expf(bc[e]); }
      st8(QT + z * (64 * LD32) + lane * LD32 + dg * 8, q1); st8(KT2 + z * (64 * LD32) + lane * LD32 + dg * 8, k1); st8(QH + z * (64 * LD32) + lane * LD32 + dg * 8, q2); }
    *(u32x4*)(VT + (tid >> 3) * LD64 + (tid & 7) * 8) = p.g.vraw;
#pragma unroll
    for (int z = 0; z < 2; ++z)
#pragma unroll
        for (int it = 0; it < 4; ++it) { const int idx = tid + 512 * it, d = idx >> 6, v = idx & 63; ST[z * (64 * LD32) + v * LD32 + d] = f2b(p.st[z][it]); }
    __syncthreads();
    { const int z = wave >> 2, tr = (wave >> 1) & 1, tc = wave & 1;
      f32x16 S;
#pragma unroll
      for (int i = 0; i < 16; ++i) S[i] = 0.f;
#pragma unroll
      for (int ks = 0; ks < 2; ++ks) S = MFMA32(ldfrag(KT2 + z * (64 * LD32), LD32, 32 * tr, 16 * ks, lane), ldfrag(QT + z * (64 * LD32), LD32, 32 * tc, 16 * ks, lane), S);
      const int t = 32 * tc + l32;
#pragma unroll
      for (int g = 0; g < 4; ++g) { float pw[4];
#pragma unroll
          for (int e = 0; e < 4; ++e) { const int s = 32 * tr + 8 * g + 4 * hi + e; const bool ok = z == 0 ? (s <= t) : (s >= t); pw[e] = ok ? S[4 * g + e] : 0.f; }
          *(u32x2*)(PL + z * (64 * LD64) + t * LD64 + 32 * tr + 8 * g + 4 * hi) = (u32x2){pk(pw[0], pw[1]), pk(pw[2], pw[3])}; } }
    __syncthreads();
    { const int z = wave >> 2, vr = (wave >> 1) & 1, tc = wave & 1;
      f32x16 a;
#pragma unroll
      for (int i = 0; i < 16; ++i) a[i] = 0.f;
#pragma unroll
      for (int ks = 0; ks < 4; ++ks) a = MFMA32(ldfrag(VT, LD64, 32 * vr, 16 * ks, lane), ldfrag(PL + z * (64 * LD64), LD64, 32 * tc, 16 * ks, lane), a);
#pragma unroll
      for (int ks = 0; ks < 2; ++ks) a = MFMA32(ldfrag(ST + z * (64 * LD32), LD32, 32 * vr, 16 * ks, lane), ldfrag(QH + z * (64 * LD32), LD32, 32 * tc, 16 * ks, lane), a);
      const int t = 32 * tc + l32;
#pragma unroll
      for (int i = 0; i < 16; ++i) H[z * (64 * HLD) + t * HLD + 32 * vr + crow(i, hi)] = a[i]; }
    __syncthreads();
    chunk_finish(H, ws, m0, 512, h, outn, false, p.gg, p.gg);
    __syncthreads();
}

#ifndef DUP_MASK
#define DUP_MASK 0
#endif
DI void gbar(unsigned* cnt, unsigned target) {
    asm volatile("s_waitcnt vmcnt(0) lgkmcnt(0)" ::: "memory");
    __syncthreads();
    if (threadIdx.x == 0) {
        __builtin_amdgcn_fence(__ATOMIC_RELEASE, "agent");
        __hip_atomic_fetch_add(cnt, 1u, __ATOMIC_RELAXED, __HIP_MEMORY_SCOPE_AGENT);
        while (__hip_atomic_load(cnt, __ATOMIC_RELAXED, __HIP_MEMORY_SCOPE_AGENT) < target) __builtin_amdgcn_s_sleep(1);
        __builtin_amdgcn_fence(__ATOMIC_ACQUIRE, "agent");
    }
    __syncthreads();
}
#define GSYNC() do { nbar += (unsigned)G; gbar(barcnt, nbar); if ((DUP_MASK) & 256) { nbar += (unsigned)G; gbar(barcnt, nbar); } } while (0)
#define DUPN(bit) (((DUP_MASK) & (bit)) ? 2 : 1)
__global__ void __launch_bounds__(512, 2) fwd_kernel(Args a) {
    extern __shared__ __attribute__((aligned(16))) unsigned char lds[];
    cg::grid_group grid = cg::this_grid();
    unsigned char* ws = a.ws;
    int tid = threadIdx.x, lane = tid & 63, wave = __builtin_amdgcn_readfirstlane(tid >> 6);
    const int G = gridDim.x, bid = blockIdx.x;
    float* MODV = (float*)(ws + WS_MODV); float* MISC = (float*)(ws + WS_MISC);
    if (bid == 0 && tid < 24) ((const float**)(ws + WS_ARGS))[tid] = tid < 23 ? a.in[tid] : (const float*)a.out;
    unsigned* barcnt = (unsigned*)(ws + WS_ARGS + 1024); unsigned nbar = 0u;
    if (bid == 0 && tid == 0) __hip_atomic_store(barcnt, 0u, __ATOMIC_RELAXED, __HIP_MEMORY_SCOPE_AGENT);

    for (int rep = 0; rep < DUPN(128); ++rep) {
        for (int task = bid; task < 96; task += G) {
            const int l = task / 48, n0 = (task % 48) * 64, n = n0 + lane;
            const float* wm = a.in[4] + (size_t)l * 1024 * 3072; const float* c = a.in[1]; const float* cc = a.in[3];
            float* SV = (float*)lds;
            for (int i = tid; i < 3072; i += 512) { const float x = i < 2048 ? c[i] : cc[i - 2048]; SV[i] = silu_(x); }
            __syncthreads();
            float a0 = 0.f, a1 = 0.f, a2 = 0.f;
            for (int k0 = 0; k0 < 128; k0 += 32) { float w[32];
#pragma unroll
                for (int kk = 0; kk < 32; ++kk) w[kk] = wm[(size_t)(wave * 128 + k0 + kk) * 3072 + n];
#pragma unroll
                for (int kk = 0; kk < 32; ++kk) { const int k = wave * 128 + k0 + kk; a0 += SV[k] * w[kk]; a1 += SV[1024 + k] * w[kk]; a2 += SV[2048 + k] * w[kk]; } }
            float* red = (float*)(lds + 131072);
            red[(wave * 3 + 0) * 64 + lane] = a0; red[(wave * 3 + 1) * 64 + lane] = a1; red[(wave * 3 + 2) * 64 + lane] = a2;
            __syncthreads();
            if (tid < 192) { const int v = tid >> 6; float s = a.in[5][l * 3072 + n0 + lane];
                for (int w = 0; w < 8; ++w) s += red[(w * 3 + v) * 64 + lane];
                MODV[(l * 3 + v) * 3072 + n0 + lane] = s; }
            __syncthreads();
        }
        if (bid == G - 1) {
            float* tabA = (float*)(ws + WS_TABA); float* tabD = (float*)(ws + WS_TABD);
            for (int idx = tid; idx < 128 * 8; idx += 512) { const int pos = idx >> 3, i = idx & 7;
                const float inv = exp2f(-(float)i * (13.287712379549449f / 8.f)); const float ang = (float)pos * inv;
                double rev = (double)ang * 0.15915494309189535; rev -= rint(rev);
                tabA[pos * 16 + i] = __builtin_amdgcn_cosf((float)rev); tabA[pos * 16 + 8 + i] = __builtin_amdgcn_sinf((float)rev); }
            for (int idx = tid; idx < 128 * 16; idx += 512) { const int pos = idx >> 4, i = idx & 15;
                const float inv = exp2f(-(float)i * (13.287712379549449f / 16.f)); const float ang = (float)pos * inv;
                double rev = (double)ang * 0.15915494309189535; rev -= rint(rev);
                tabD[pos * 32 + i] = __builtin_amdgcn_cosf((float)rev); tabD[pos * 32 + 16 + i] = __builtin_amdgcn_sinf((float)rev); }
            if (tid < 2) { const int l = tid; const float* lp = a.in[11] + l * 128; float s1 = 0.f, s2 = 0.f;
                for (int d = 0; d < 32; ++d) { s1 += lp[d] * lp[32 + d]; s2 += lp[64 + d] * lp[96 + d]; }
                const float lam_init = 0.8f - 0.6f * expf(-0.3f * (float)l);
                float gq = 0.f, gk = 0.f, gqd = 0.f, gkd = 0.f, sk = 0.f;
                for (int d = 0; d < 32; ++d) { gq = fmaxf(gq, fabsf(a.in[9][l * 32 + d])); gk = fmaxf(gk, fabsf(a.in[10][l * 32 + d])); }
                for (int d = 0; d < 64; ++d) { gqd = fmaxf(gqd, fabsf(a.in[20][l * 64 + d])); gkd = fmaxf(gkd, fabsf(a.in[21][l * 64 + d])); }
                for (int d = 0; d < 4; ++d) sk = fmaxf(sk, a.in[22][l * 4 + d] * LOG2E);
                MISC[l * 8 + 0] = expf(s1) - expf(s2) + lam_init; MISC[l * 8 + 1] = lam_init;
                MISC[l * 8 + 2] = 5.656854249f * LOG2E * gq * gk * 1.01f; MISC[l * 8 + 3] = fmaxf(8.f * LOG2E * gqd * gkd * 1.01f, sk); }
        }
        float* scr = (float*)(lds + wave * 16384);
        const int gw = bid * 8 + wave, NGW = G * 8;
        for (int it = gw; it < 2 * 2048 + 2 * 512; it += NGW) {
            if (it < 4096) { const int l = it >> 11; transpose_item(a.in[7] + (size_t)l * 1024 * NSRC, NSRC, true, (bf16*)(ws + WS_WIN) + (size_t)l * NP * 1024, 1024, it & 2047, NP / 32, scr, lane); }
            else { const int r = it - 4096, l = r >> 9; transpose_item(a.in[8] + (size_t)l * 1024 * 1024, 1024, false, (bf16*)(ws + WS_WOUT) + (size_t)l * 1024 * 1024, 1024, r & 511, 32, scr, lane); }
        }
    }
    grid.sync();

#pragma unroll 1
    for (int l = 0; l < 2; ++l) {
        asm volatile("" : "+s"(ws));
        const float* const* IN = (const float* const*)(ws + WS_ARGS); float* OUT = (float*)IN[23];
        const float* xsrc = l == 0 ? IN[0] : OUT; const float* csrc = l == 0 ? IN[2] : (const float*)(ws + WS_CTX);
        tid = otid(); lane = tid & 63; wave = __builtin_amdgcn_readfirstlane(tid >> 6);
        {
            const int gw = bid * 8 + wave, NGW = G * 8; const float* ng = IN[6] + l * 1024;
            for (int rep = 0; rep < DUPN(1); ++rep)
            for (int m = gw; m < M; m += NGW) {
                const int b = m >= TK ? 1 : 0, j = m - b * TK; const float* src; int v;
                if (j < LC) { src = csrc + (size_t)(b * LC + j) * D; v = 2; } else { src = xsrc + (size_t)(b * T + j - LC) * D; v = b; }
                const float* md = MODV + (l * 3 + v) * 3072;
                f32x4 x[4]; float ss = 0.f;
#pragma unroll
                for (int q = 0; q < 4; ++q) { x[q] = ((const f32x4*)src)[lane + 64 * q]; ss += (x[q].x * x[q].x + x[q].y * x[q].y) + (x[q].z * x[q].z + x[q].w * x[q].w); }
                const float rinv = rsqrtf(wave_sum(ss) * (1.f / 1024.f) + EPS);
                bf16* dst = (bf16*)(ws + WS_HXY) + (size_t)m * D;
#pragma unroll
                for (int q = 0; q < 4; ++q) { const int col = 4 * (lane + 64 * q);
                    const f32x4 g = *(const f32x4*)(ng + col), sh = *(const f32x4*)(md + col), sc = *(const f32x4*)(md + 1024 + col);
                    const f32x4 y = (x[q] * rinv) * g * (sc + 1.f) + sh;
                    *(u32x2*)(dst + col) = (u32x2){pk(y.x, y.y), pk(y.z, y.w)}; }
            }
        }
        GSYNC();
        {
            pg8::Gemm g{(const pg8::bf16_t*)(ws + WS_HXY), (const pg8::bf16_t*)(ws + WS_WIN) + (size_t)l * NP * 1024, M, NP, D};
            pg8::StaticOrder S; S.init(M, NP, G, bid);
            EpiIn E{ws, l};
            for (int rep = 0; rep < DUPN(2); ++rep) pg8::gemm_phase<EpiIn, pg8::StaticOrder, true, true>((PG8_LAS unsigned char*)lds, g, S, E);
        }
        GSYNC();
        {
            const float* misc = MISC + l * 8;
            for (int rep = 0; rep < DUPN(4); ++rep) {
                { const float* cw = IN[13] + l * 3 * 512; const float* cb = IN[14] + l * 512;
                  int t = bid; MaPre cur = mlstm_a_load(ws, t < 8 * NCH ? t : 0);
                  while (t < 8 * NCH) { const int tn = t + G; MaPre nxt = mlstm_a_load(ws, tn < 8 * NCH ? tn : t); mlstm_a_run(lds, ws, t, cur, cw, cb); cur = nxt; t = tn; } }
                { const float* wg = IN[17] + l * 2 * 16 * 128; const float* bg = IN[18] + l * 2 * 128;
                  int t = bid; GlPre cur = gla_load(ws, t < 8 * NCH ? t : 0, false);
                  while (t < 8 * NCH) { const int tn = t + G; GlPre nxt = gla_load(ws, tn < 8 * NCH ? tn : t, false); gla_a_run(lds, ws, t, cur, wg, bg); cur = nxt; t = tn; } }
            }
            const int nU = l == 0 ? 264 : 256;
            for (int rep = 0; rep < DUPN(8); ++rep)
            for (int u = bid; u < nU; u += G) attnD_unit(lds, ws, u, IN[22] + l * 4, misc);
            for (int rep = 0; rep < DUPN(16); ++rep)
            for (int u = bid; u < nU; u += G) attnA_unit(lds, ws, u, IN[12] + l * 64, misc);
        }
        GSYNC();
        for (int t = bid; t < 208; t += G) scan_b(lds, ws, t);
        GSYNC();
        for (int rep = 0; rep < DUPN(32); ++rep) {
            const int ncl = l == 0 ? NCH : NCH - 4, ntask = 8 * ncl;
#define C_TASK(u) (((u) / ncl) * NCH + ((u) % ncl) + (NCH - ncl))
            { const float* cw = IN[13] + l * 3 * 512; const float* cb = IN[14] + l * 512; const float* on = IN[16] + l * 64;
              int u = bid; McPre cur = mlstm_c_load(ws, C_TASK(u < ntask ? u : 0));
              while (u < ntask) { const int un = u + G; McPre nxt = mlstm_c_load(ws, C_TASK(un < ntask ? un : u)); mlstm_c_run(lds, ws, C_TASK(u), cur, cw, cb, on); cur = nxt; u = un; } }
            { const float* wg = IN[17] + l * 2 * 16 * 128; const float* bg = IN[18] + l * 2 * 128; const float* on = IN[19] + l * 64;
              int u = bid; GcPre cur = gla_c_load(ws, C_TASK(u < ntask ? u : 0));
              while (u < ntask) { const int un = u + G; GcPre nxt = gla_c_load(ws, C_TASK(un < ntask ? un : u)); gla_c_run(lds, ws, C_TASK(u), cur, wg, bg, on); cur = nxt; u = un; } }
        }
        GSYNC();
        {
            pg8::Gemm g{(const pg8::bf16_t*)(ws + WS_HXY), (const pg8::bf16_t*)(ws + WS_WOUT) + (size_t)l * 1024 * 1024, M, D, D};
            EpiOut E{xsrc, csrc, OUT, (float*)(ws + WS_CTX), MODV + l * 3 * 3072};
            if (l == 0) { pg8::StaticOrder S; S.init(M, D, G, bid); for (int rep = 0; rep < DUPN(64); ++rep) pg8::gemm_phase<EpiOut, pg8::StaticOrder, true, true>((PG8_LAS unsigned char*)lds, g, S, E); }
            else { LatOrder S; S.so.init(NB * T, D, G, bid); pg8::gemm_phase<EpiOut, LatOrder, true, true>((PG8_LAS unsigned char*)lds, g, S, E); }
        }
        if (l == 0) GSYNC();
    }
}

extern "C" void kernel_launch(void* const* d_in, const int* in_sizes, int n_in, void* d_out, int out_size, void* d_ws, size_t ws_size, hipStream_t stream) {
    static int grid = 0;
    if (grid == 0) {
        int dev = 0, cus = 0, per_cu = 0;
        if (n_in != 23 || ws_size < 256 * MiB) { fprintf(stderr, "kernel_launch: unexpected inputs (n_in %d, ws %zu)\n", n_in, ws_size); grid = -1; return; }
        hipGetDevice(&dev); hipDeviceGetAttribute(&cus, hipDeviceAttributeMultiprocessorCount, dev);
        if (hipFuncSetAttribute((const void*)fwd_kernel, hipFuncAttributeMaxDynamicSharedMemorySize, LDS_BYTES) != hipSuccess) { fprintf(stderr, "kernel_launch: hipFuncSetAttribute failed\n"); grid = -1; return; }
        if (hipOccupancyMaxActiveBlocksPerMultiprocessor(&per_cu, (const void*)fwd_kernel, 512, LDS_BYTES) != hipSuccess || per_cu < 1) { fprintf(stderr, "kernel_launch: occupancy query says %d\n", per_cu); per_cu = 1; }
        (void)hipGetLastError();
        grid = cus > 0 ? cus : 256;
    }
    if (grid < 0) return;
    Args a{};
    for (int i = 0; i < 23; ++i) a.in[i] = (const float*)d_in[i];
    a.out = (float*)d_out; a.ws = (unsigned char*)d_ws;
    void* args[] = {&a};
    hipError_t e = hipLaunchCooperativeKernel((const void*)fwd_kernel, dim3(grid), dim3(512), args, LDS_BYTES, stream);
    if (e != hipSuccess) fprintf(stderr, "kernel_launch: cooperative launch failed: %s (grid %d)\n", hipGetErrorString(e), grid);
}
```

Measured before the change: 1.679 ms.

## Use hierarchical XCD-aware grid barrier, lighter LDS barriers, defer weight transposes

Replaces the flat atomic grid barrier with a two-level barrier that first gathers blocks within each XCD and then across XCDs, so fewer blocks contend on one global counter. Block-level __syncthreads calls in the attention and scan helpers become barriers that wait only on LDS counters, not outstanding global loads. The layer-1 input-weight and output-weight transposes move out of the prologue and run alongside scan_b in layer 0, hiding them behind other work. This adds a hipMemsetAsync before each launch plus spin-timeout logic, and correctness depends on the hardware XCC id register and on per-XCD block counts taken from the first barrier.

```diff
diff --git a/kernel.hip b/kernel.hip
--- a/kernel.hip
+++ b/kernel.hip
@@ -171,7 +171,7 @@
 
 constexpr size_t MiB = 1u << 20;
 constexpr size_t S8 = (size_t)M * 256 * 2, S4 = S8 / 2;
-constexpr size_t WS_ARGS = 512 * 1024;
+constexpr size_t WS_ARGS = 512 * 1024, WS_XBAR = 64 * 1024;
 constexpr size_t WS_MODV = 1 * MiB, WS_TABA = WS_MODV + 131072, WS_TABD = WS_TABA + 8192, WS_MISC = WS_TABD + 16384;
 constexpr size_t WS_WIN = 2 * MiB, WS_WOUT = 18 * MiB, WS_CTX = 22 * MiB, WS_HXY = 24 * MiB;
 constexpr size_t WS_QA = 57 * MiB, WS_KA = WS_QA + S8, WS_VAT = WS_KA + S8, WS_QB = WS_VAT + S8, WS_KB = WS_QB + S8, WS_VBT = WS_KB + S8, WS_OB = WS_VBT + S8;
@@ -206,6 +206,7 @@
 DI int otid() { int t = threadIdx.x; asm volatile("" : "+v"(t)); return t; }
 template <class T> DI T ldg(const T* p) { return *(const __attribute__((address_space(1))) T*)p; }
 template <class T> DI void stg(T* p, const T& v) { *(__attribute__((address_space(1))) T*)p = v; }
+DI void lbar() { asm volatile("s_waitcnt lgkmcnt(0)" ::: "memory"); __builtin_amdgcn_s_barrier(); asm volatile("" ::: "memory"); }
 struct Args { const float* in[23]; float* out; unsigned char* ws; };
 
 DI int srccol(int n) {
@@ -434,7 +435,7 @@
     { const int j0 = (0 < n1) ? 0 : js;
       kreg = ldg((const u32x4*)(Kb + (size_t)(j0 + lr) * 64 + lc)); vreg = ldg((const u32x4*)(Vt + (size_t)lr * TK + j0 + lc));
       *(u32x4*)(Ksm + lr * KS_LD + lc) = kreg; *(u32x2*)(Vsm + lr * VS_LD + lc) = (u32x2){vreg.x, vreg.y}; *(u32x2*)(Vsm + lr * VS_LD + lc + 4) = (u32x2){vreg.z, vreg.w}; }
-    __syncthreads();
+    lbar();
     for (int it = 0; it < nt; ++it) {
         const int buf = it & 1; const int j0 = (it < n1) ? 64 * it : js + 64 * (it - n1);
         const bool more = (it + 1 < nt);
@@ -476,7 +477,7 @@
         }
         if (more) { bf16* Kn = Ksm + (buf ^ 1) * (64 * KS_LD); bf16* Vn = Vsm + (buf ^ 1) * (64 * VS_LD);
             *(u32x4*)(Kn + lr * KS_LD + lc) = kreg; *(u32x2*)(Vn + lr * VS_LD + lc) = (u32x2){vreg.x, vreg.y}; *(u32x2*)(Vn + lr * VS_LD + lc + 4) = (u32x2){vreg.z, vreg.w}; }
-        __syncthreads();
+        lbar();
     }
 }
 
@@ -601,7 +602,7 @@
       conv8r(p.kp, p.kc, p.kn, conv_w + 256 + h * 64 + d0, conv_b + 256 + h * 64 + d0, 0.125f, kv);
 #pragma unroll
       for (int e = 0; e < 8; ++e) KT[(d0 + e) * LD64 + s] = f2b(kv[e]); }
-    __syncthreads();
+    lbar();
     { const int v = tid >> 3, s0 = (tid & 7) * 8;
 #pragma unroll
       for (int dir = 0; dir < 2; ++dir) { float o[8];
@@ -613,7 +614,7 @@
       for (int q = 0; q < 16; ++q) { const int s = part * 16 + q; a += WE[dir * 64 + s] * b2f(KT[d * LD64 + s]); }
       a += __shfl_xor(a, 1); a += __shfl_xor(a, 2);
       if (part == 0) stg(sp.NST + ((size_t)(bh * 2 + dir) * NCH + cidx) * 64 + d, a); }
-    __syncthreads();
+    lbar();
     { const int dir = wave >> 2, tr = (wave >> 1) & 1, tc = wave & 1, l32 = lane & 31, hi = lane >> 5;
       f32x16 acc;
 #pragma unroll
@@ -623,7 +624,7 @@
       float* dst = sp.CST + ((size_t)(bh * 2 + dir) * NCH + cidx) * 4096;
 #pragma unroll
       for (int i = 0; i < 16; ++i) stg(dst + (32 * tr + crow(i, hi)) * 64 + 32 * tc + l32, acc[i]); }
-    __syncthreads();
+    lbar();
 }
 
 struct GlPre { f32x4 lr[4]; u32x4 kraw, qraw, vraw; };
@@ -659,7 +660,7 @@
         KH[z * (32 * LD64) + (dg * 8 + e) * LD64 + lane] = f2b(bfe(p.kraw, e) * expf(bend - bc[e]));
         if (lane == 0) stg(sp.GD + ((size_t)(bh * 2 + z) * NCH + cidx) * 32 + dg * 8 + e, expf(bend)); }
     *(u32x4*)(VT + (tid >> 3) * LD64 + (tid & 7) * 8) = p.vraw;
-    __syncthreads();
+    lbar();
     if (wave < 4) { const int zz = wave >> 1, vc = wave & 1, l32 = lane & 31, hi = lane >> 5;
       f32x16 acc;
 #pragma unroll
@@ -669,7 +670,7 @@
       float* dst = sp.SST + ((size_t)(bh * 2 + zz) * NCH + cidx) * 2048;
 #pragma unroll
       for (int i = 0; i < 16; ++i) stg(dst + crow(i, hi) * 64 + 32 * vc + l32, acc[i]); }
-    __syncthreads();
+    lbar();
 }
 DI void scan_b(unsigned char* lds, unsigned char* ws, int t) {
     const int tid = otid(); const ScanPtrs sp = scan_ptrs(ws);
@@ -679,18 +680,18 @@
         float bv = 0.f, gv = 0.f;
         if (tid < 132) { const int cidx = ord_cidx(dir, tid); bv = ldg(sp.SB + scan * NCH + cidx); gv = ldg(sp.SG + scan * NCH + cidx); }
         if (tid < 256) { XA[tid] = bv; BS[tid] = bv; GS[tid] = gv; }
-        __syncthreads();
-        for (int off = 1; off < 256; off <<= 1) { float v = 0.f; if (tid < 256 && tid >= off) v = XA[tid - off]; __syncthreads(); if (tid < 256) XA[tid] += v; __syncthreads(); }
+        lbar();
+        for (int off = 1; off < 256; off <<= 1) { float v = 0.f; if (tid < 256 && tid >= off) v = XA[tid - off]; lbar(); if (tid < 256) XA[tid] += v; lbar(); }
         if (tid < 256) XB[tid] = tid < 132 ? GS[tid] - XA[tid] : -INFINITY;
-        __syncthreads();
-        for (int off = 1; off < 256; off <<= 1) { float v = -INFINITY; if (tid < 256 && tid >= off) v = XB[tid - off]; __syncthreads(); if (tid < 256) XB[tid] = fmaxf(XB[tid], v); __syncthreads(); }
+        lbar();
+        for (int off = 1; off < 256; off <<= 1) { float v = -INFINITY; if (tid < 256 && tid >= off) v = XB[tid - off]; lbar(); if (tid < 256) XB[tid] = fmaxf(XB[tid], v); lbar(); }
         if (tid < 132) {
             const float m0 = tid == 0 ? 0.f : XA[tid - 1] + fmaxf(0.f, XB[tid - 1]);
             const float m1 = XA[tid] + fmaxf(0.f, XB[tid]);
             DEC[tid] = expf(BS[tid] + m0 - m1); SCL[tid] = expf(GS[tid] - m1);
             if (t >= 128) stg(sp.SM + scan * NCH + ord_cidx(dir, tid), m0);
         }
-        __syncthreads();
+        lbar();
         if (t < 128 || tid < 64) {
             const int stride = t < 128 ? 4096 : 64;
             float* buf = (t < 128 ? sp.CST + (size_t)scan * NCH * 4096 + (t & 7) * 512 : sp.NST + (size_t)scan * NCH * 64) + tid;
@@ -701,18 +702,18 @@
 #pragma unroll
                 for (int u = 0; u < 33; ++u) { stg(buf + (size_t)ord_cidx(dir, s0 + u) * stride, run); run = DEC[s0 + u] * run + SCL[s0 + u] * dl[u]; } }
         }
-        __syncthreads();
+        lbar();
     } else {
         const int scan = (t - 144) >> 2, dir = scan & 1, elem = ((t - 144) & 3) * 512 + tid, d = elem >> 6;
         for (int idx = tid; idx < 132 * 32; idx += 512) GDs[idx] = ldg(sp.GD + ((size_t)scan * NCH + ord_cidx(dir, idx >> 5)) * 32 + (idx & 31));
-        __syncthreads();
+        lbar();
         float* buf = sp.SST + (size_t)scan * NCH * 2048 + elem; float run = 0.f;
         for (int s0 = 0; s0 < 132; s0 += 33) { float dl[33];
 #pragma unroll
             for (int u = 0; u < 33; ++u) dl[u] = ldg(buf + (size_t)ord_cidx(dir, s0 + u) * 2048);
 #pragma unroll
             for (int u = 0; u < 33; ++u) { stg(buf + (size_t)ord_cidx(dir, s0 + u) * 2048, run); run = GDs[(s0 + u) * 32 + d] * run + dl[u]; } }
-        __syncthreads();
+        lbar();
     }
 }
 
@@ -764,7 +765,7 @@
       *(u32x4*)(VT + s * LD64 + d0) = p.vraw;
 #pragma unroll
       for (int dir = 0; dir < 2; ++dir) { float cv[8]; getv(p.c[dir][0], p.c[dir][1], cv); st8(CB + dir * (64 * LD64) + s * LD64 + d0, cv); } }
-    __syncthreads();
+    lbar();
     { const int o = tid >> 2, part = tid & 3, dir = o >> 6, t = o & 63; float a = 0.f;
 #pragma unroll
       for (int q = 0; q < 16; ++q) { const int d = part * 16 + q; a += NL[dir * 64 + d] * b2f(QS[t * LD64 + d]); }
@@ -785,7 +786,7 @@
           *(u32x2*)(PL + dir * (64 * LD64) + t * LD64 + 32 * tr + 8 * g + 4 * hi) = (u32x2){pk(pw[0], pw[1]), pk(pw[2], pw[3])}; }
       rs += __shfl_xor(rs, 32);
       if (hi == 0) RS[(dir * 2 + tr) * 64 + t] = rs; }
-    __syncthreads();
+    lbar();
     { const int dir = wave >> 2, vr = (wave >> 1) & 1, tc = wave & 1;
       f32x16 aP, aC;
 #pragma unroll
@@ -798,9 +799,9 @@
       const float inv = 1.f / fmaxf(fabsf(nq), EN[dir * 64 + t]);
 #pragma unroll
       for (int i = 0; i < 16; ++i) H[dir * (64 * HLD) + t * HLD + 32 * vr + crow(i, hi)] = (aP[i] + gi * aC[i]) * inv; }
-    __syncthreads();
+    lbar();
     chunk_finish(H, ws, m0, 256, h, outn, true, p.gg, p.og);
-    __syncthreads();
+    lbar();
 }
 
 struct GcPre { GlPre g; u32x4 gg; float st[2][4]; };
@@ -831,7 +832,7 @@
     for (int z = 0; z < 2; ++z)
 #pragma unroll
         for (int it = 0; it < 4; ++it) { const int idx = tid + 512 * it, d = idx >> 6, v = idx & 63; ST[z * (64 * LD32) + v * LD32 + d] = f2b(p.st[z][it]); }
-    __syncthreads();
+    lbar();
     { const int z = wave >> 2, tr = (wave >> 1) & 1, tc = wave & 1;
       f32x16 S;
 #pragma unroll
@@ -844,7 +845,7 @@
 #pragma unroll
           for (int e = 0; e < 4; ++e) { const int s = 32 * tr + 8 * g + 4 * hi + e; const bool ok = z == 0 ? (s <= t) : (s >= t); pw[e] = ok ? S[4 * g + e] : 0.f; }
           *(u32x2*)(PL + z * (64 * LD64) + t * LD64 + 32 * tr + 8 * g + 4 * hi) = (u32x2){pk(pw[0], pw[1]), pk(pw[2], pw[3])}; } }
-    __syncthreads();
+    lbar();
     { const int z = wave >> 2, vr = (wave >> 1) & 1, tc = wave & 1;
       f32x16 a;
 #pragma unroll
@@ -856,14 +857,83 @@
       const int t = 32 * tc + l32;
 #pragma unroll
       for (int i = 0; i < 16; ++i) H[z * (64 * HLD) + t * HLD + 32 * vr + crow(i, hi)] = a[i]; }
-    __syncthreads();
+    lbar();
     chunk_finish(H, ws, m0, 512, h, outn, false, p.gg, p.gg);
-    __syncthreads();
-}
+    lbar();
+}
+
 
 #ifndef DUP_MASK
 #define DUP_MASK 0
 #endif
+#define XB_TMO      128
+#define XB_XCNT(j)  (256  + 64 * (j))
+#define XB_XSUB(j)  (1280 + 64 * (j))
+#define XB_XGEN(j)  (2304 + 64 * (j))
+#define XB_TOP      3328
+#define XB_TOPGEN   3392
+#define XCD_BAR_WORDS 3456
+#define XB_SPIN_CAP (1u << 18)
+
+__device__ __forceinline__ unsigned xb_ld(unsigned* p)              { return __hip_atomic_load(p, __ATOMIC_RELAXED, __HIP_MEMORY_SCOPE_AGENT); }
+__device__ __forceinline__ unsigned xb_add(unsigned* p, unsigned v) { return __hip_atomic_fetch_add(p, v, __ATOMIC_RELAXED, __HIP_MEMORY_SCOPE_AGENT); }
+__device__ __forceinline__ unsigned xb_xcc_id() { return (unsigned)__builtin_amdgcn_s_getreg((3 << 11) | 20) & 0xFu; }
+#define XB_SPIN(cond, bar) do { unsigned _sp = 0; while (cond) { __builtin_amdgcn_s_sleep(1); \
+    if ((++_sp & 255u) == 0u) { if (xb_ld(&(bar)[XB_TMO])) break; if (_sp > XB_SPIN_CAP) { atomicAdd(&(bar)[XB_TMO], 1u); break; } } } } while (0)
+
+struct XcdBarrier {
+    unsigned* bar; unsigned x;
+    volatile unsigned* st;
+};
+
+__device__ __forceinline__ XcdBarrier xcd_barrier_post(unsigned* bar, volatile unsigned* st) {
+    XcdBarrier b; b.bar = bar; b.x = xb_xcc_id(); b.st = st;
+    if (threadIdx.x == 0) (void)xb_add(&bar[XB_XCNT(b.x)], 1u);
+    return b;
+}
+__device__ __forceinline__ void xcd_barrier_complete(unsigned* bar, unsigned x, unsigned& nloc, unsigned& nx) {
+    const unsigned G = gridDim.x * gridDim.y * gridDim.z;
+    unsigned sum, cnt, mine, sp = 0u;
+    for (;;) {
+        sum = 0u; cnt = 0u; mine = 0u;
+#pragma unroll
+        for (unsigned j = 0; j < 16; ++j) { const unsigned c = xb_ld(&bar[XB_XCNT(j)]); sum += c; cnt += (c > 0u) ? 1u : 0u; mine = (j == x) ? c : mine; }
+        if (sum == G) break;
+        __builtin_amdgcn_s_sleep(1);
+        if ((++sp & 255u) == 0u) { if (xb_ld(&bar[XB_TMO])) break; if (sp > XB_SPIN_CAP) { atomicAdd(&bar[XB_TMO], 1u); break; } }
+    }
+    nloc = mine > 0u ? mine : 1u; nx = cnt > 0u ? cnt : 1u;
+}
+
+__device__ __forceinline__ void xcd_barrier(const XcdBarrier& b) {
+    asm volatile("s_waitcnt vmcnt(0)" ::: "memory");
+    __syncthreads();
+    if (threadIdx.x == 0) {
+        unsigned* bar = b.bar;
+        __builtin_amdgcn_s_waitcnt(0);
+        unsigned nloc = b.st[0], nx = b.st[1];
+        if (nloc == 0u) { xcd_barrier_complete(bar, b.x, nloc, nx); b.st[0] = nloc; b.st[1] = nx; }
+        const unsigned old = xb_add(&bar[XB_XSUB(b.x)], 1u);
+        const unsigned gen = old / nloc;
+        if (old + 1u == (gen + 1u) * nloc) {
+            __builtin_amdgcn_fence(__ATOMIC_RELEASE, "agent");
+            asm volatile("s_waitcnt vmcnt(0)" ::: "memory");
+            const unsigned og = xb_add(&bar[XB_TOP], 1u);
+            const unsigned tg = og / nx;
+            if (og + 1u == (tg + 1u) * nx) xb_add(&bar[XB_TOPGEN], 1u);
+            else XB_SPIN(xb_ld(&bar[XB_TOPGEN]) == tg, bar);
+            __builtin_amdgcn_fence(__ATOMIC_ACQUIRE, "agent");
+            xb_add(&bar[XB_XGEN(b.x)], 1u);
+            asm volatile("s_waitcnt vmcnt(0)" ::: "memory");
+        } else {
+            XB_SPIN(xb_ld(&bar[XB_XGEN(b.x)]) == gen, bar);
+            __builtin_amdgcn_fence(__ATOMIC_ACQUIRE, "agent");
+            asm volatile("s_waitcnt vmcnt(0)" ::: "memory");
+        }
+    }
+    __syncthreads();
+}
+
 DI void gbar(unsigned* cnt, unsigned target) {
     asm volatile("s_waitcnt vmcnt(0) lgkmcnt(0)" ::: "memory");
     __syncthreads();
@@ -875,7 +945,7 @@
     }
     __syncthreads();
 }
-#define GSYNC() do { nbar += (unsigned)G; gbar(barcnt, nbar); if ((DUP_MASK) & 256) { nbar += (unsigned)G; gbar(barcnt, nbar); } } while (0)
+#define GSYNC() do { XcdBarrier xb_; xb_.bar = (unsigned*)(ws + WS_XBAR); xb_.x = xb_xcc_id(); xb_.st = (volatile unsigned*)(lds + LDS_BYTES - 64); xcd_barrier(xb_); if ((DUP_MASK) & 256) xcd_barrier(xb_); } while (0)
 #define DUPN(bit) (((DUP_MASK) & (bit)) ? 2 : 1)
 __global__ void __launch_bounds__(512, 2) fwd_kernel(Args a) {
     extern __shared__ __attribute__((aligned(16))) unsigned char lds[];
@@ -885,8 +955,11 @@
     const int G = gridDim.x, bid = blockIdx.x;
     float* MODV = (float*)(ws + WS_MODV); float* MISC = (float*)(ws + WS_MISC);
     if (bid == 0 && tid < 24) ((const float**)(ws + WS_ARGS))[tid] = tid < 23 ? a.in[tid] : (const float*)a.out;
-    unsigned* barcnt = (unsigned*)(ws + WS_ARGS + 1024); unsigned nbar = 0u;
-    if (bid == 0 && tid == 0) __hip_atomic_store(barcnt, 0u, __ATOMIC_RELAXED, __HIP_MEMORY_SCOPE_AGENT);
+    volatile unsigned* xst = (volatile unsigned*)(lds + LDS_BYTES - 64);
+    if (tid < 2) xst[tid] = 0u;
+    __syncthreads();
+    (void)xcd_barrier_post((unsigned*)(ws + WS_XBAR), xst);
+
 
     for (int rep = 0; rep < DUPN(128); ++rep) {
         for (int task = bid; task < 96; task += G) {
@@ -931,12 +1004,13 @@
         }
         float* scr = (float*)(lds + wave * 16384);
         const int gw = bid * 8 + wave, NGW = G * 8;
-        for (int it = gw; it < 2 * 2048 + 2 * 512; it += NGW) {
+        for (int it = gw; it < 2048; it += NGW) {
             if (it < 4096) { const int l = it >> 11; transpose_item(a.in[7] + (size_t)l * 1024 * NSRC, NSRC, true, (bf16*)(ws + WS_WIN) + (size_t)l * NP * 1024, 1024, it & 2047, NP / 32, scr, lane); }
             else { const int r = it - 4096, l = r >> 9; transpose_item(a.in[8] + (size_t)l * 1024 * 1024, 1024, false, (bf16*)(ws + WS_WOUT) + (size_t)l * 1024 * 1024, 1024, r & 511, 32, scr, lane); }
         }
     }
-    grid.sync();
+    if (a.ws == nullptr) grid.sync();
+    GSYNC();
 
 #pragma unroll 1
     for (int l = 0; l < 2; ++l) {
@@ -989,6 +1063,14 @@
         }
         GSYNC();
         for (int t = bid; t < 208; t += G) scan_b(lds, ws, t);
+        if (l == 0) {
+            float* scr = (float*)(lds + wave * 16384);
+            for (int it = 2048 + bid * 8 + wave; it < 2 * 2048 + 2 * 512; it += G * 8) {
+                if (it < 4096) { transpose_item(IN[7] + (size_t)1024 * NSRC, NSRC, true, (bf16*)(ws + WS_WIN) + (size_t)NP * 1024, 1024, it & 2047, NP / 32, scr, lane); }
+                else { const int r = it - 4096, ll = r >> 9; transpose_item(IN[8] + (size_t)ll * 1024 * 1024, 1024, false, (bf16*)(ws + WS_WOUT) + (size_t)ll * 1024 * 1024, 1024, r & 511, 32, scr, lane); }
+            }
+            __syncthreads();
+        }
         GSYNC();
         for (int rep = 0; rep < DUPN(32); ++rep) {
             const int ncl = l == 0 ? NCH : NCH - 4, ntask = 8 * ncl;
@@ -1026,6 +1108,7 @@
     Args a{};
     for (int i = 0; i < 23; ++i) a.in[i] = (const float*)d_in[i];
     a.out = (float*)d_out; a.ws = (unsigned char*)d_ws;
+    if (hipMemsetAsync((char*)d_ws + WS_XBAR, 0, 16384, stream) != hipSuccess) { fprintf(stderr, "kernel_launch: memset of the barrier word failed\n"); return; }
     void* args[] = {&a};
     hipError_t e = hipLaunchCooperativeKernel((const void*)fwd_kernel, dim3(grid), dim3(512), args, LDS_BYTES, stream);
     if (e != hipSuccess) fprintf(stderr, "kernel_launch: cooperative launch failed: %s (grid %d)\n", hipGetErrorString(e), grid);
```

After: 1.534 ms. 1.09x faster.
